# Kernel tuning notes

Measured on AMD Instinct MI355X. Metric: run time of the kernel, lower is better.

Reference implementation:

```python
"""Hybrid diffusion / flow-matching backbone: 4 layers of parallel head groups
(bidirectional RG-LRU | windowed GQA with sinks | bidirectional Mamba-2 SSD)
over a context prefix plus latent tokens, adaLN-modulated.

Inputs:  x (BATCH, SEQ, D_MODEL) latent tokens, c (BATCH, D_MODEL) conditioning,
         ctx (BATCH, CTX_LEN, D_MODEL) context tokens, c_ctx (D_MODEL,) context modulation,
         plus per-layer parameters stacked on a leading DEPTH axis.
Output:  (BATCH, SEQ, D_MODEL) latent stream after DEPTH layers.
"""
import jax, jax.numpy as jnp
from jax import lax
import numpy as np

D_MODEL = 2048
BATCH = 8
SEQ = 2048
DEPTH = 4

GRID_W = 64
CTX_LEN = 256
EPS = 1e-6

CONV_W = 4
CONV_LEFT = 2

LRU_WIDTH = D_MODEL // 2
LRU_BLOCKS = 16
LRU_BLOCK = LRU_WIDTH // LRU_BLOCKS
LRU_C = 8.0

HEAD_DIM = 128
ATT_HEADS = D_MODEL // 256
ATT_KV_HEADS = 2
ATT_GROUP = ATT_HEADS // ATT_KV_HEADS
ATT_WIDTH = ATT_HEADS * HEAD_DIM
KV_WIDTH = ATT_KV_HEADS * HEAD_DIM
WINDOW = 128
ATT_BLOCK = 128
ROPE_THETA = 10000.0

SSD_WIDTH = D_MODEL // 2
SSD_HEAD_DIM = 64
SSD_HEADS = SSD_WIDTH // SSD_HEAD_DIM
SSD_GROUPS = 2
SSD_HPG = SSD_HEADS // SSD_GROUPS
SSD_STATE = 128
SSD_CHUNK = 128
SSD_BC = SSD_GROUPS * SSD_STATE
SSD_CONV_CH = SSD_WIDTH + 2 * SSD_BC

MIX_WIDTH = LRU_WIDTH + ATT_WIDTH + SSD_WIDTH
IN_SIZES = (LRU_WIDTH, LRU_WIDTH, ATT_WIDTH, KV_WIDTH, KV_WIDTH, ATT_WIDTH, SSD_CONV_CH, SSD_WIDTH, SSD_HEADS)
IN_WIDTH = sum(IN_SIZES)


def rmsnorm(x, w):
    xf = x.astype(jnp.float32)
    y = xf * lax.rsqrt(jnp.mean(xf * xf, axis=-1, keepdims=True) + EPS)
    return (y * w.astype(jnp.float32)).astype(x.dtype)


def modulation(cond, ada_w, ada_b):
    m = jax.nn.silu(cond) @ ada_w + ada_b
    return jnp.split(m, 3, axis=-1)


def split_cols(p):
    idx, acc = [], 0
    for s in IN_SIZES[:-1]:
        acc += s
        idx.append(acc)
    return jnp.split(p, idx, axis=-1)


def dwconv_centred(x, w, b):
    ch = x.shape[-1]
    y = lax.conv_general_dilated(x, w[:, None, :], window_strides=(1,),
                                 padding=[(CONV_LEFT, CONV_W - 1 - CONV_LEFT)],
                                 dimension_numbers=('NWC', 'WIO', 'NWC'),
                                 feature_group_count=ch)
    return y + b


def maybe_flip(t, rev):
    return jnp.flip(t, axis=1) if rev else t


def rope_2d(n_lat):
    rows = n_lat // GRID_W
    row = jnp.repeat(jnp.arange(rows), GRID_W).astype(jnp.float32)
    col = jnp.tile(jnp.arange(GRID_W), rows).astype(jnp.float32)
    n_freq = HEAD_DIM // 4
    inv = ROPE_THETA ** (-jnp.arange(n_freq, dtype=jnp.float32) / n_freq)
    ang = jnp.concatenate([row[:, None] * inv, col[:, None] * inv], axis=-1)
    return jnp.cos(ang), jnp.sin(ang)


def apply_rope(x, cos, sin):
    x1, x2 = jnp.split(x, 2, axis=-1)
    c = cos[None, :, None, :].astype(x.dtype)
    s = sin[None, :, None, :].astype(x.dtype)
    return jnp.concatenate([x1 * c - x2 * s, x1 * s + x2 * c], axis=-1)


def linear_scan(a, b, reverse):
    def combine(l, r):
        al, bl = l
        ar, br = r
        return al * ar, ar * bl + br
    _, h = lax.associative_scan(combine, (a, b), axis=1, reverse=reverse)
    return h


def rglru_scan(xc, w_a, b_a, w_x, b_x, lam, h0, reverse):
    bsz, L, W = xc.shape
    xf = xc.astype(jnp.float32)
    xb = xf.reshape(bsz, L, LRU_BLOCKS, LRU_BLOCK)
    r = jax.nn.sigmoid(jnp.einsum('blhi,hij->blhj', xb, w_a.astype(jnp.float32)).reshape(bsz, L, W) + b_a)
    i = jax.nn.sigmoid(jnp.einsum('blhi,hij->blhj', xb, w_x.astype(jnp.float32)).reshape(bsz, L, W) + b_x)
    log_a = -LRU_C * r * jax.nn.softplus(-lam.astype(jnp.float32))
    a = jnp.exp(log_a)
    b = jnp.sqrt(-jnp.expm1(2.0 * log_a)) * (i * xf)
    first = L - 1 if reverse else 0
    b = b.at[:, first].add(a[:, first] * h0)
    h = linear_scan(a, b, reverse)
    h_last = h[:, 0] if reverse else h[:, -1]
    return h, h_last


def rglru_mixer(xc, xl, conv_w, conv_b, ga_w, ga_b, gx_w, gx_b, lam):
    xc = dwconv_centred(xc, conv_w, conv_b)
    xl = dwconv_centred(xl, conv_w, conv_b)
    bsz = xl.shape[0]
    outs_c, outs_l = [], []
    for d, rev in enumerate((False, True)):
        h0 = jnp.zeros((bsz, LRU_WIDTH), jnp.float32)
        h_c, hc_last = rglru_scan(xc, ga_w[d], ga_b[d], gx_w[d], gx_b[d], lam[d], h0, rev)
        h_l, _ = rglru_scan(xl, ga_w[d], ga_b[d], gx_w[d], gx_b[d], lam[d], hc_last, rev)
        outs_c.append(h_c)
        outs_l.append(h_l)
    return (outs_c[0] + outs_c[1]).astype(xc.dtype), (outs_l[0] + outs_l[1]).astype(xl.dtype)


def window_attention(qc, kc, vc, ql, kl, vl, sink):
    bsz, S = ql.shape[:2]
    C = kc.shape[1]
    nb = S // ATT_BLOCK
    scale = HEAD_DIM ** -0.5
    sink_f = sink.astype(jnp.float32).reshape(ATT_KV_HEADS, ATT_GROUP)
    qb = ql.reshape(bsz, nb, ATT_BLOCK, ATT_KV_HEADS, ATT_GROUP, HEAD_DIM)
    pad = ((0, 0), (ATT_BLOCK, ATT_BLOCK), (0, 0), (0, 0))
    kp = jnp.pad(kl, pad).reshape(bsz, nb + 2, ATT_BLOCK, ATT_KV_HEADS, HEAD_DIM)
    vp = jnp.pad(vl, pad).reshape(bsz, nb + 2, ATT_BLOCK, ATT_KV_HEADS, HEAD_DIM)
    kb = jnp.concatenate([kp[:, :-2], kp[:, 1:-1], kp[:, 2:]], axis=2)
    vb = jnp.concatenate([vp[:, :-2], vp[:, 1:-1], vp[:, 2:]], axis=2)
    s_lat = jnp.einsum('bnqkgd,bnjkd->bnkgqj', qb, kb).astype(jnp.float32) * scale
    s_ctx = jnp.einsum('bnqkgd,bckd->bnkgqc', qb, kc).astype(jnp.float32) * scale
    qpos = jnp.arange(nb)[:, None] * ATT_BLOCK + jnp.arange(ATT_BLOCK)[None]
    kpos = jnp.arange(nb)[:, None] * ATT_BLOCK - ATT_BLOCK + jnp.arange(3 * ATT_BLOCK)[None]
    rel = qpos[:, :, None] - kpos[:, None, :]
    valid = (jnp.abs(rel) <= WINDOW) & (kpos[:, None, :] >= 0) & (kpos[:, None, :] < S)
    s_lat = jnp.where(valid[None, :, None, None], s_lat, -jnp.inf)
    sink_l = jnp.broadcast_to(sink_f[None, None, :, :, None, None], s_lat.shape[:-1] + (1,))
    p = jax.nn.softmax(jnp.concatenate([s_lat, s_ctx, sink_l], axis=-1), axis=-1)
    nk = 3 * ATT_BLOCK
    p_lat = p[..., :nk].astype(vl.dtype)
    p_ctx = p[..., nk:nk + C].astype(vl.dtype)
    o_l = jnp.einsum('bnkgqj,bnjkd->bnqkgd', p_lat, vb) + jnp.einsum('bnkgqc,bckd->bnqkgd', p_ctx, vc)
    o_l = o_l.reshape(bsz, S, ATT_WIDTH)
    qcg = qc.reshape(bsz, C, ATT_KV_HEADS, ATT_GROUP, HEAD_DIM)
    s_cc = jnp.einsum('bqkgd,bckd->bkgqc', qcg, kc).astype(jnp.float32) * scale
    sink_c = jnp.broadcast_to(sink_f[None, :, :, None, None], s_cc.shape[:-1] + (1,))
    pc = jax.nn.softmax(jnp.concatenate([s_cc, sink_c], axis=-1), axis=-1)[..., :C].astype(vc.dtype)
    o_c = jnp.einsum('bkgqc,bckd->bqkgd', pc, vc).reshape(bsz, C, ATT_WIDTH)
    return o_c, o_l


def ssd_chunked(x, dt, A, Bm, Cm, h0):
    bsz, L = x.shape[:2]
    Q = SSD_CHUNK
    nc = L // Q
    G, R = SSD_GROUPS, SSD_HPG
    x = x.astype(jnp.float32).reshape(bsz, nc, Q, G, R, SSD_HEAD_DIM)
    dt = dt.reshape(bsz, nc, Q, G, R)
    Bm = Bm.astype(jnp.float32).reshape(bsz, nc, Q, G, SSD_STATE)
    Cm = Cm.astype(jnp.float32).reshape(bsz, nc, Q, G, SSD_STATE)
    Acs = jnp.cumsum(dt * A.reshape(G, R), axis=2)
    A_last = Acs[:, :, -1]
    seg = Acs[:, :, :, None] - Acs[:, :, None, :]
    tril = jnp.tril(jnp.ones((Q, Q), bool))[:, :, None, None]
    decay = jnp.exp(jnp.where(tril, seg, -jnp.inf))
    CB = jnp.einsum('bcign,bcjgn->bcijg', Cm, Bm)
    Wm = CB[..., None] * decay * dt[:, :, None]
    y_diag = jnp.einsum('bcijgr,bcjgrp->bcigrp', Wm, x)
    w_state = jnp.exp(A_last[:, :, None] - Acs) * dt
    states = jnp.einsum('bcjgn,bcjgrp->bcgrpn', Bm, x * w_state[..., None])
    def step(h, inp):
        dec, st = inp
        return jnp.exp(dec)[..., None, None] * h + st, h
    h_final, h_in = lax.scan(step, h0, (jnp.moveaxis(A_last, 1, 0), jnp.moveaxis(states, 1, 0)))
    h_in = jnp.moveaxis(h_in, 0, 1)
    y_off = jnp.einsum('bcign,bcgrpn->bcigrp', Cm, h_in) * jnp.exp(Acs)[..., None]
    y = (y_diag + y_off).reshape(bsz, L, SSD_HEADS, SSD_HEAD_DIM)
    return y, h_final


def ssd_prep(xbc, conv_w, conv_b):
    xbc = jax.nn.silu(dwconv_centred(xbc, conv_w, conv_b))
    xs, Bm, Cm = jnp.split(xbc, [SSD_WIDTH, SSD_WIDTH + SSD_BC], axis=-1)
    bsz, L = xs.shape[:2]
    return (xs.reshape(bsz, L, SSD_HEADS, SSD_HEAD_DIM),
            Bm.reshape(bsz, L, SSD_GROUPS, SSD_STATE),
            Cm.reshape(bsz, L, SSD_GROUPS, SSD_STATE))


def ssd_mixer(xbc_c, z_c, dt_c, xbc_l, z_l, dt_l, conv_w, conv_b, dt_bias, A_log, D_skip, norm_w):
    xc, Bc, Cc = ssd_prep(xbc_c, conv_w, conv_b)
    xl, Bl, Cl = ssd_prep(xbc_l, conv_w, conv_b)
    bsz = xl.shape[0]
    Df = D_skip.astype(jnp.float32)[:, None]
    y_c = Df * xc.astype(jnp.float32)
    y_l = Df * xl.astype(jnp.float32)
    for d, rev in enumerate((False, True)):
        A = -jnp.exp(A_log[d].astype(jnp.float32))
        dtc = jax.nn.softplus(dt_c.astype(jnp.float32) + dt_bias[d])
        dtl = jax.nn.softplus(dt_l.astype(jnp.float32) + dt_bias[d])
        h0 = jnp.zeros((bsz, SSD_GROUPS, SSD_HPG, SSD_HEAD_DIM, SSD_STATE), jnp.float32)
        yc_d, hc = ssd_chunked(maybe_flip(xc, rev), maybe_flip(dtc, rev), A,
                               maybe_flip(Bc, rev), maybe_flip(Cc, rev), h0)
        yl_d, _ = ssd_chunked(maybe_flip(xl, rev), maybe_flip(dtl, rev), A,
                              maybe_flip(Bl, rev), maybe_flip(Cl, rev), hc)
        y_c = y_c + maybe_flip(yc_d, rev)
        y_l = y_l + maybe_flip(yl_d, rev)
    y_c = y_c.reshape(bsz, -1, SSD_WIDTH).astype(xbc_c.dtype)
    y_l = y_l.reshape(bsz, -1, SSD_WIDTH).astype(xbc_l.dtype)
    return rmsnorm(y_c * jax.nn.silu(z_c), norm_w), rmsnorm(y_l * jax.nn.silu(z_l), norm_w)


def hybrid_layer(ctx_h, x, c, c_ctx, cos, sin, update_ctx,
                 norm_w, ada_w, ada_b, w_in,
                 lru_conv_w, lru_conv_b, lru_ga_w, lru_ga_b, lru_gx_w, lru_gx_b, lru_lambda,
                 att_q_norm, att_k_norm, att_sink,
                 ssd_conv_w, ssd_conv_b, ssd_dt_bias, ssd_A_log, ssd_D, ssd_norm_w, w_out):
    bsz, S = x.shape[:2]
    C = ctx_h.shape[1]
    shift_l, scale_l, gate_l = modulation(c, ada_w, ada_b)
    shift_c, scale_c, gate_c = modulation(c_ctx, ada_w, ada_b)
    u_l = rmsnorm(x, norm_w) * (1.0 + scale_l[:, None]) + shift_l[:, None]
    u_c = rmsnorm(ctx_h, norm_w) * (1.0 + scale_c) + shift_c
    lx_c, lg_c, q_c, k_c, v_c, ag_c, xbc_c, z_c, dt_c = split_cols(u_c @ w_in)
    lx_l, lg_l, q_l, k_l, v_l, ag_l, xbc_l, z_l, dt_l = split_cols(u_l @ w_in)
    lru_c, lru_l = rglru_mixer(lx_c, lx_l, lru_conv_w, lru_conv_b, lru_ga_w, lru_ga_b,
                               lru_gx_w, lru_gx_b, lru_lambda)
    qc = rmsnorm(q_c.reshape(bsz, C, ATT_HEADS, HEAD_DIM), att_q_norm)
    kc = rmsnorm(k_c.reshape(bsz, C, ATT_KV_HEADS, HEAD_DIM), att_k_norm)
    vc = v_c.reshape(bsz, C, ATT_KV_HEADS, HEAD_DIM)
    ql = apply_rope(rmsnorm(q_l.reshape(bsz, S, ATT_HEADS, HEAD_DIM), att_q_norm), cos, sin)
    kl = apply_rope(rmsnorm(k_l.reshape(bsz, S, ATT_KV_HEADS, HEAD_DIM), att_k_norm), cos, sin)
    vl = v_l.reshape(bsz, S, ATT_KV_HEADS, HEAD_DIM)
    att_c, att_l = window_attention(qc, kc, vc, ql, kl, vl, att_sink)
    ssd_c, ssd_l = ssd_mixer(xbc_c, z_c, dt_c, xbc_l, z_l, dt_l, ssd_conv_w, ssd_conv_b,
                             ssd_dt_bias, ssd_A_log, ssd_D, ssd_norm_w)
    mix_l = jnp.concatenate([lru_l * jax.nn.silu(lg_l), att_l * jax.nn.silu(ag_l), ssd_l], axis=-1)
    x_new = x + gate_l[:, None] * (mix_l @ w_out)
    if update_ctx:
        mix_c = jnp.concatenate([lru_c * jax.nn.silu(lg_c), att_c * jax.nn.silu(ag_c), ssd_c], axis=-1)
        ctx_h = ctx_h + gate_c * (mix_c @ w_out)
    return ctx_h, x_new


def setup_inputs(seed: int = 0) -> dict:
    key = jax.random.key(seed)
    ks = jax.random.split(key, 28)
    f32 = jnp.float32
    nrm = lambda k, shape, s: jax.random.normal(k, shape, f32) * s
    a0 = jax.random.uniform(ks[14], (DEPTH, 2, LRU_WIDTH), f32, 0.9, 0.999)
    s_gate = a0 ** (1.0 / LRU_C)
    lru_lambda = jnp.log(s_gate) - jnp.log1p(-s_gate)
    dt0 = jnp.exp(jax.random.uniform(ks[19], (DEPTH, 2, SSD_HEADS), f32, np.log(1e-3), np.log(1e-1)))
    ssd_dt_bias = dt0 + jnp.log(-jnp.expm1(-dt0))
    ssd_A_log = jnp.log(jax.random.uniform(ks[20], (DEPTH, 2, SSD_HEADS), f32, 1.0, 16.0))
    return {
        'x': nrm(ks[0], (BATCH, SEQ, D_MODEL), 1.0),
        'c': nrm(ks[1], (BATCH, D_MODEL), 1.0),
        'ctx': nrm(ks[2], (BATCH, CTX_LEN, D_MODEL), 1.0),
        'c_ctx': nrm(ks[3], (D_MODEL,), 1.0),
        'norm_w': 1.0 + nrm(ks[4], (DEPTH, D_MODEL), 0.02),
        'ada_w': nrm(ks[5], (DEPTH, D_MODEL, 3 * D_MODEL), 0.5 * D_MODEL ** -0.5),
        'ada_b': nrm(ks[6], (DEPTH, 3 * D_MODEL), 0.01),
        'w_in': nrm(ks[7], (DEPTH, D_MODEL, IN_WIDTH), D_MODEL ** -0.5),
        'lru_conv_w': nrm(ks[8], (DEPTH, CONV_W, LRU_WIDTH), CONV_W ** -0.5),
        'lru_conv_b': nrm(ks[9], (DEPTH, LRU_WIDTH), 0.01),
        'lru_ga_w': nrm(ks[10], (DEPTH, 2, LRU_BLOCKS, LRU_BLOCK, LRU_BLOCK), LRU_BLOCK ** -0.5),
        'lru_ga_b': nrm(ks[11], (DEPTH, 2, LRU_WIDTH), 0.01),
        'lru_gx_w': nrm(ks[12], (DEPTH, 2, LRU_BLOCKS, LRU_BLOCK, LRU_BLOCK), LRU_BLOCK ** -0.5),
        'lru_gx_b': nrm(ks[13], (DEPTH, 2, LRU_WIDTH), 0.01),
        'lru_lambda': lru_lambda,
        'att_q_norm': 1.0 + nrm(ks[15], (DEPTH, HEAD_DIM), 0.02),
        'att_k_norm': 1.0 + nrm(ks[16], (DEPTH, HEAD_DIM), 0.02),
        'att_sink': nrm(ks[17], (DEPTH, ATT_HEADS), 0.5),
        'ssd_conv_w': nrm(ks[18], (DEPTH, CONV_W, SSD_CONV_CH), CONV_W ** -0.5),
        'ssd_conv_b': nrm(ks[21], (DEPTH, SSD_CONV_CH), 0.01),
        'ssd_dt_bias': ssd_dt_bias,
        'ssd_A_log': ssd_A_log,
        'ssd_D': 1.0 + nrm(ks[22], (DEPTH, SSD_HEADS), 0.1),
        'ssd_norm_w': 1.0 + nrm(ks[23], (DEPTH, SSD_WIDTH), 0.02),
        'w_out': nrm(ks[24], (DEPTH, MIX_WIDTH, D_MODEL), MIX_WIDTH ** -0.5),
    }


def reference(x, c, ctx, c_ctx, norm_w, ada_w, ada_b, w_in,
              lru_conv_w, lru_conv_b, lru_ga_w, lru_ga_b, lru_gx_w, lru_gx_b, lru_lambda,
              att_q_norm, att_k_norm, att_sink,
              ssd_conv_w, ssd_conv_b, ssd_dt_bias, ssd_A_log, ssd_D, ssd_norm_w, w_out):
    cos, sin = rope_2d(x.shape[1])
    ctx_h = ctx
    for l in range(DEPTH):
        ctx_h, x = hybrid_layer(
            ctx_h, x, c, c_ctx, cos, sin, l < DEPTH - 1,
            norm_w[l], ada_w[l], ada_b[l], w_in[l],
            lru_conv_w[l], lru_conv_b[l], lru_ga_w[l], lru_ga_b[l], lru_gx_w[l], lru_gx_b[l], lru_lambda[l],
            att_q_norm[l], att_k_norm[l], att_sink[l],
            ssd_conv_w[l], ssd_conv_b[l], ssd_dt_bias[l], ssd_A_log[l], ssd_D[l], ssd_norm_w[l], w_out[l])
    return x
```

## Files before the change

kernel.hip:

```cpp
#include <hip/hip_runtime.h>
#include <hip/hip_cooperative_groups.h>
#include <cstdio>
#include <cstdint>
namespace cg = cooperative_groups;
#define DUP_X1A 0
#define DUP_X1B 0
#define DUP_ATT 0
#define DUP_X3A 0
#define DUP_X3B 0
#define DUP_G1 0
#define DUP_P0 0
#define DUP_NORM 0
#define DUP_SYNC 0
#define DUP_E1 0
#define DUP_SWEEP 0
#define DUP_STATES 0
#define DUP_FINAL 0
#define AMODE 0
#define FMODE 0
#define DUP_X1Q 0
#define DUP_ATTQ 0
#define DUP_X3Q 0

__device__ __forceinline__ int tidx() { int t = (int)threadIdx.x; asm volatile("" : "+v"(t)); return t; }

namespace pg8 {
#define PG8_LAS __attribute__((address_space(3)))
typedef unsigned short bf16_t;
typedef short bf16x8 __attribute__((ext_vector_type(8)));
typedef float f32x4 __attribute__((ext_vector_type(4)));
typedef unsigned u32x4 __attribute__((ext_vector_type(4)));
constexpr int BM = 256, BK = 64, HALF = 128, HTB = HALF * BK * 2  , STAGE_BYTES = 8 * HTB, NXCD = 8, WGM = 8;

__host__ __device__ __forceinline__ int lds_byte(int r, int c) { const int st = (r >> 4) * 2 + (c >> 5), rr = r & 15, cc = c & 31, ob = rr * 64 + cc * 2; return st * 1024 + (ob ^ (((ob >> 9) & 1) << 5)); }
__host__ __device__ __forceinline__ void stage_rc(int b, int& R, int& C) { const int st = b / 1024, sb = b % 1024, swz = sb ^ (((sb >> 9) & 1) << 5); R = (st >> 1) * 16 + swz / 64; C = (st & 1) * 32 + (swz % 64) / 2; }
__host__ __device__ __forceinline__ int perm32(int rho) { const int n = rho >> 4, i = rho & 15; return 8 * (i >> 2) + 4 * n + (i & 3); }

struct Unit { int pm, pn; };
struct Gemm { const bf16_t* A; const bf16_t* Bt; int M, N, K; };

struct Order {
    int nM, nN, nwg, G, c, skipctx;
    __device__ void init(int nM_, int nN_, int G_, int c_, int skip_) { nM = nM_; nN = nN_; nwg = nM * nN; G = G_; c = c_; skipctx = skip_; }
    __device__ bool next(int i, Unit& u) const {
        const long L = (long)i * G + c; if (L >= nwg) return false;
        int wgid = (int)L; { const int q = nwg / NXCD, r = nwg % NXCD, xcd = wgid % NXCD, off = wgid / NXCD; wgid = (xcd < r ? xcd * (q + 1) : r * (q + 1) + (xcd - r) * q) + off; }
        const int nig = WGM * nN, gid = wgid / nig, fm = gid * WGM, gsz = (nM - fm) < WGM ? (nM - fm) : WGM;
        int pm = fm + ((wgid % nig) % gsz); u.pn = (wgid % nig) / gsz;
        if (skipctx) pm = (pm >> 3) * 9 + 1 + (pm & 7);
        u.pm = pm; return true;
    }
    __device__ __forceinline__ void a_ready(const Unit&) const {}
    __device__ __forceinline__ void done(const Unit&) const {}
};
typedef __bf16 bf16x2_t __attribute__((ext_vector_type(2)));
typedef float f32x2_t __attribute__((ext_vector_type(2)));
__device__ __forceinline__ unsigned cvt_pk_bf16(float lo, float hi) { f32x2_t v = {lo, hi}; bf16x2_t b = __builtin_convertvector(v, bf16x2_t); return __builtin_bit_cast(unsigned, b); }

template <class Epi, class Sched>
__device__ __forceinline__ void gemm_phase(PG8_LAS unsigned char* lds, const Gemm g, const Sched& S, const Epi& E) {
    const int tid = tidx(), wid = __builtin_amdgcn_readfirstlane(tid >> 6), lane = tid & 63, wr = wid >> 2, wc = wid & 3, fr = lane & 15, fq = lane >> 4;
    const int K = g.K, nt = K / BK;
    unsigned voffA[2], voffB[2];
#pragma unroll
    for (int i = 0; i < 2; ++i) { int R, C; stage_rc(tid * 16 + i * 8192, R, C); const int Rb = Epi::PERM ? ((R & ~31) + perm32(R & 31)) : R;
        voffA[i] = (unsigned)(R * K + C) * 2u; voffB[i] = (unsigned)(Rb * K + C) * 2u; }
    const size_t kstep = (size_t)(BK * 2);
    const size_t hstep = (size_t)HALF * K * 2;
    const size_t tstep = 2 * hstep;
    const unsigned ldsw = (unsigned)wid * 1024u;
    const int aoff = lds_byte(wr * 64 + fr, fq * 8), boff = lds_byte(wc * 32 + fr, fq * 8);
#define PG8_SA(b, h) (((b) * 2 + (h)) * HTB)
#define PG8_SB(b, h) ((4 + (b) * 2 + (h)) * HTB)
#define PG8_STAGE(bufoff, gbase, voff) do { _Pragma("unroll") for (int _i = 0; _i < 2; ++_i) \
        __builtin_amdgcn_global_load_lds((const unsigned*)((const char*)(gbase) + (voff)[_i]), (PG8_LAS unsigned*)(lds + (bufoff) + ldsw + _i * 8192), 16, 0, 0); } while (0)
#define PG8_LDA(dst, b, h) do { _Pragma("unroll") for (int m = 0; m < 4; ++m) _Pragma("unroll") for (int k = 0; k < 2; ++k) dst[m][k] = *(const PG8_LAS bf16x8*)(lds + PG8_SA(b, h) + aoff + m * 2048 + k * 1024); } while (0)
#define PG8_LDB(dst, b, h) do { _Pragma("unroll") for (int n = 0; n < 2; ++n) _Pragma("unroll") for (int k = 0; k < 2; ++k) dst[n][k] = *(const PG8_LAS bf16x8*)(lds + PG8_SB(b, h) + boff + n * 2048 + k * 1024); } while (0)
#define PG8_MMA(ai, bj, At, Bt) do { __builtin_amdgcn_s_setprio(1); _Pragma("unroll") for (int m = 0; m < 4; ++m) _Pragma("unroll") for (int n = 0; n < 2; ++n) _Pragma("unroll") for (int k = 0; k < 2; ++k) \
        acc[ai][bj][m][n] = __builtin_amdgcn_mfma_f32_16x16x32_bf16(Bt[n][k], At[m][k], acc[ai][bj][m][n], 0, 0, 0); __builtin_amdgcn_s_setprio(0); } while (0)
#define PG8_WAIT_V(n) asm volatile("s_waitcnt vmcnt(" #n ")" ::: "memory")
#define PG8_WAIT_L(n) asm volatile("s_waitcnt lgkmcnt(" #n ")" ::: "memory")
#define PG8_BAR __builtin_amdgcn_s_barrier()
#define PG8_SCHED __builtin_amdgcn_sched_barrier(0)
    Unit cur, nxt; int ui = 0;
    if (!S.next(0, cur)) return;
    f32x4 acc[2][2][4][2];
#pragma unroll
    for (int a = 0; a < 2; ++a)
#pragma unroll
        for (int b = 0; b < 2; ++b)
#pragma unroll
            for (int m = 0; m < 4; ++m)
#pragma unroll
                for (int n = 0; n < 2; ++n) acc[a][b][m][n] = (f32x4){0.f, 0.f, 0.f, 0.f};
    bf16x8 At[4][2], B0[2][2], B1[2][2];
    const char* cA = (const char*)g.A + (size_t)cur.pm * tstep; const char* cB = (const char*)g.Bt + (size_t)cur.pn * tstep;
    S.a_ready(cur);
    PG8_STAGE(PG8_SB(0, 0), cB, voffB); PG8_STAGE(PG8_SA(0, 0), cA, voffA); PG8_STAGE(PG8_SB(0, 1), cB + hstep, voffB); PG8_STAGE(PG8_SA(0, 1), cA + hstep, voffA);
    if (wr == 1) PG8_BAR;
    PG8_WAIT_V(4); PG8_BAR;
    PG8_STAGE(PG8_SB(1, 0), cB + kstep, voffB); PG8_STAGE(PG8_SA(1, 0), cA + kstep, voffA); PG8_STAGE(PG8_SB(1, 1), cB + hstep + kstep, voffB);
    PG8_WAIT_V(6); PG8_BAR;
    for (;;) {
        const bool has_next = S.next(ui + 1, nxt);
        const char* nA = has_next ? (const char*)g.A + (size_t)nxt.pm * tstep : cA; const char* nB = has_next ? (const char*)g.Bt + (size_t)nxt.pn * tstep : cB;
        for (int t = 0; t < nt; t += 2) {
            const bool last = (t == nt - 2);
            const char* a1 = cA + (size_t)(t + 1) * kstep;
            const char* a2 = last ? nA : cA + (size_t)(t + 2) * kstep; const char* b2 = last ? nB : cB + (size_t)(t + 2) * kstep;
            const char* a3 = a2 + kstep; const char* b3 = b2 + kstep;
            if (last && has_next) S.a_ready(nxt);
            PG8_LDB(B0, 0, 0); PG8_SCHED; PG8_LDA(At, 0, 0); PG8_STAGE(PG8_SA(1, 1), a1 + hstep, voffA);
            PG8_WAIT_L(8); PG8_BAR; PG8_WAIT_L(0); PG8_MMA(0, 0, At, B0); PG8_BAR; PG8_SCHED;
            PG8_LDB(B1, 0, 1); PG8_STAGE(PG8_SB(0, 0), b2, voffB);
            PG8_BAR; PG8_WAIT_L(0); PG8_MMA(0, 1, At, B1); PG8_BAR;
            PG8_LDA(At, 0, 1); PG8_STAGE(PG8_SA(0, 0), a2, voffA);
            PG8_BAR; PG8_WAIT_L(0); PG8_MMA(1, 0, At, B0); PG8_BAR; PG8_SCHED;
            PG8_STAGE(PG8_SB(0, 1), b2 + hstep, voffB);
            PG8_WAIT_V(6); PG8_BAR; PG8_MMA(1, 1, At, B1); PG8_BAR;
            PG8_LDB(B0, 1, 0); PG8_SCHED; PG8_LDA(At, 1, 0); PG8_STAGE(PG8_SA(0, 1), a2 + hstep, voffA);
            PG8_WAIT_L(8); PG8_BAR; PG8_WAIT_L(0); PG8_MMA(0, 0, At, B0); PG8_BAR; PG8_SCHED;
            PG8_LDB(B1, 1, 1); PG8_STAGE(PG8_SB(1, 0), b3, voffB);
            PG8_BAR; PG8_WAIT_L(0); PG8_MMA(0, 1, At, B1); PG8_BAR;
            PG8_LDA(At, 1, 1); PG8_STAGE(PG8_SA(1, 0), a3, voffA);
            PG8_BAR; PG8_WAIT_L(0); PG8_MMA(1, 0, At, B0); PG8_BAR; PG8_SCHED;
            PG8_STAGE(PG8_SB(1, 1), b3 + hstep, voffB);
            PG8_WAIT_V(6); PG8_BAR; PG8_MMA(1, 1, At, B1); PG8_BAR;
        }
        if constexpr (!Epi::AFTER_DRAIN) { E(acc, cur, wr, wc, fr, fq); S.done(cur); }
        if (!has_next) break;
#pragma unroll
        for (int a = 0; a < 2; ++a)
#pragma unroll
            for (int b = 0; b < 2; ++b)
#pragma unroll
                for (int m = 0; m < 4; ++m)
#pragma unroll
                    for (int n = 0; n < 2; ++n) acc[a][b][m][n] = (f32x4){0.f, 0.f, 0.f, 0.f};
        cur = nxt; cA = nA; cB = nB; ++ui;
    }
    PG8_WAIT_V(0);
    if (wr == 0) PG8_BAR;
    PG8_BAR;
    if constexpr (Epi::AFTER_DRAIN) { E.fused(acc, cur, wr, wc, fr, fq, lds, wid, lane); S.done(cur); }
#undef PG8_SA
#undef PG8_SB
#undef PG8_STAGE
#undef PG8_LDA
#undef PG8_LDB
#undef PG8_MMA
#undef PG8_WAIT_V
#undef PG8_WAIT_L
#undef PG8_BAR
#undef PG8_SCHED
}
}

using pg8::bf16_t; using pg8::bf16x8; using pg8::f32x4; using pg8::cvt_pk_bf16;
typedef float f32x16 __attribute__((ext_vector_type(16)));
typedef float f32x8 __attribute__((ext_vector_type(8)));
typedef unsigned u32x2 __attribute__((ext_vector_type(2)));
typedef unsigned u32x4 __attribute__((ext_vector_type(4)));

constexpr int DM = 2048, TPB = 2304, NTOK = 18432, LDP = 7424, MIXW = 3072, NCH = 18;
constexpr int C_LX = 0, C_LG = 1024, C_Q = 2048, C_K = 3072, C_V = 3328, C_AG = 3584, C_XBC = 4608, C_Z = 6144, C_DT = 7168;
constexpr size_t SZ_WTIN = (size_t)4 * 7424 * 2048 * 2, SZ_WTOUT = (size_t)4 * 2048 * 3072 * 2, SZ_MOD = (size_t)4 * 9 * 6144 * 4, SZ_U = (size_t)NTOK * 2048 * 2,
                 SZ_P = (size_t)NTOK * LDP * 2, SZ_MIX = (size_t)NTOK * MIXW * 2, SZ_XB = (size_t)NTOK * 2048 * 4, SZ_ST = (size_t)8 * 2 * 18 * 16 * 8192 * 2,
                 SZ_AL = (size_t)8 * 2 * 18 * 16 * 4, SZ_SUM = (size_t)8 * 2 * 18 * 1024 * 4;
constexpr size_t OFF_WTIN = 0, OFF_WTOUT = OFF_WTIN + SZ_WTIN, OFF_MOD = OFF_WTOUT + SZ_WTOUT, OFF_U = OFF_MOD + SZ_MOD, OFF_P = OFF_U + SZ_U, OFF_MIX = OFF_P + SZ_P,
                 OFF_XB = OFF_MIX + SZ_MIX, OFF_ST = OFF_XB + SZ_XB, OFF_AL = OFF_ST + SZ_ST, OFF_SUMA = OFF_AL + SZ_AL, OFF_SUMB = OFF_SUMA + SZ_SUM, OFF_BAR = OFF_SUMB + SZ_SUM, OFF_SBC = OFF_BAR + 32768, OFF_SBT = OFF_SBC + (size_t)NTOK * 512 * 2, OFF_DTA = OFF_SBT + (size_t)8 * 18 * 2 * 16384 * 2,
                 OFF_ACS = OFF_DTA + (size_t)NTOK * 32 * 4, OFF_HINL = OFF_ACS + (size_t)NTOK * 32 * 4, OFF_GW = OFF_HINL + SZ_SUM, OFF_DTP = OFF_GW + (size_t)4 * 16 * 16384 * 2, OFF_VT = OFF_DTP + (size_t)NTOK * 16 * 4, WS_END = OFF_VT + (size_t)8 * 18 * 2 * 16384 * 2;
constexpr size_t OFF_LXC = OFF_U, OFF_SXT = OFF_U + (size_t)NTOK * 1024 * 2;
constexpr int LDS_BYTES = 131072 + 16;

struct Params {
    const float *x, *c, *ctx, *c_ctx, *norm_w, *ada_w, *ada_b, *w_in, *lru_conv_w, *lru_conv_b, *lru_ga_w, *lru_ga_b, *lru_gx_w, *lru_gx_b, *lru_lambda,
        *att_q_norm, *att_k_norm, *att_sink, *ssd_conv_w, *ssd_conv_b, *ssd_dt_bias, *ssd_A_log, *ssd_D, *ssd_norm_w, *w_out;
    float* out;
    unsigned char* ws;
};
#define WS_WTIN(p) ((bf16_t*)((p).ws + OFF_WTIN))
#define WS_WTOUT(p) ((bf16_t*)((p).ws + OFF_WTOUT))
#define WS_MOD(p) ((float*)((p).ws + OFF_MOD))
#define WS_U(p) ((bf16_t*)((p).ws + OFF_U))
#define WS_P(p) ((bf16_t*)((p).ws + OFF_P))
#define WS_MIX(p) ((bf16_t*)((p).ws + OFF_MIX))
#define WS_XB(p) ((float*)((p).ws + OFF_XB))
#define WS_ST(p) ((bf16_t*)((p).ws + OFF_ST))
#define WS_AL(p) ((float*)((p).ws + OFF_AL))
#define WS_SUMA(p) ((float*)((p).ws + OFF_SUMA))
#define WS_SUMB(p) ((float*)((p).ws + OFF_SUMB))
#define WS_LXC(p) ((bf16_t*)((p).ws + OFF_LXC))
#define WS_SXT(p) ((bf16_t*)((p).ws + OFF_SXT))
#define WS_SBC(p) ((bf16_t*)((p).ws + OFF_SBC))
#define WS_SBT(p) ((bf16_t*)((p).ws + OFF_SBT))
#define WS_DTA(p) ((float*)((p).ws + OFF_DTA))
#define WS_ACS(p) ((float*)((p).ws + OFF_ACS))
#define WS_HINL(p) ((float*)((p).ws + OFF_HINL))
#define WS_GW(p) ((bf16_t*)((p).ws + OFF_GW))
#define WS_DTP(p) ((float*)((p).ws + OFF_DTP))
#define WS_VT(p) ((bf16_t*)((p).ws + OFF_VT))

__device__ __forceinline__ float bf2f(bf16_t v) { return __uint_as_float(((unsigned)v) << 16); }
__device__ __forceinline__ bf16_t f2bf(float f) { return (bf16_t)(cvt_pk_bf16(f, 0.f) & 0xffffu); }
__device__ __forceinline__ float siluf(float v) { return v * __builtin_amdgcn_rcpf(1.f + __expf(-v)); }
__device__ __forceinline__ float sigmf(float v) { return __builtin_amdgcn_rcpf(1.f + __expf(-v)); }
__device__ __forceinline__ float softplusf(float v) { return v > 20.f ? v : log1pf(__expf(v)); }
__device__ __forceinline__ float wave_sum(float v) {
#pragma unroll
    for (int o = 1; o < 64; o <<= 1) v += __shfl_xor(v, o);
    return v;
}
__device__ __forceinline__ f32x8 unpack8(const u32x4 w) {
    f32x8 f;
    f[0] = __uint_as_float(w.x << 16); f[1] = __uint_as_float(w.x & 0xffff0000u); f[2] = __uint_as_float(w.y << 16); f[3] = __uint_as_float(w.y & 0xffff0000u);
    f[4] = __uint_as_float(w.z << 16); f[5] = __uint_as_float(w.z & 0xffff0000u); f[6] = __uint_as_float(w.w << 16); f[7] = __uint_as_float(w.w & 0xffff0000u);
    return f;
}
__device__ __forceinline__ u32x4 pack8(const f32x8 f) { u32x4 w; w.x = cvt_pk_bf16(f[0], f[1]); w.y = cvt_pk_bf16(f[2], f[3]); w.z = cvt_pk_bf16(f[4], f[5]); w.w = cvt_pk_bf16(f[6], f[7]); return w; }
__device__ __forceinline__ void lds_barrier() { asm volatile("s_waitcnt lgkmcnt(0)" ::: "memory"); __builtin_amdgcn_s_barrier(); asm volatile("" ::: "memory"); }
__device__ __forceinline__ int chunk_at(int d, int pos) { return d == 0 ? pos : (pos < 2 ? 1 - pos : 19 - pos); }
__device__ __forceinline__ int pos_of(int d, int c) { return d == 0 ? c : (c < 2 ? 1 - c : 19 - c); }
__device__ __forceinline__ int rowmap32(int reg, int lane) { return (reg & 3) + 8 * (reg >> 2) + 4 * (lane >> 5); }

template <int K> __device__ __forceinline__ void mm32(f32x16& acc, const bf16_t* A, int lda, const bf16_t* B, int ldb, int lane) {
    const bf16_t* pa = A + (lane & 31) * lda + 8 * (lane >> 5);
    const bf16_t* pb = B + (lane & 31) * ldb + 8 * (lane >> 5);
#pragma unroll
    for (int k = 0; k < K; k += 16) {
        const bf16x8 a = *(const bf16x8*)(pa + k);
        const bf16x8 b = *(const bf16x8*)(pb + k);
        acc = __builtin_amdgcn_mfma_f32_32x32x16_bf16(a, b, acc, 0, 0, 0);
    }
}

template <int NC, bool SILU, bool TRANS>
__device__ __forceinline__ void stage_conv_tile(bf16_t* dst, int ld, const bf16_t* Pb, int t0, int col0, const float* cw, int CS, const float* cb, int tid) {
    constexpr int CG = NC / 8;
    const int lo = t0 < 256 ? 0 : 256, hi = t0 < 256 ? 256 : TPB;
    for (int idx = tid; idx < 128 * CG; idx += 512) {
        int cgi, tl;
        if (TRANS) { tl = idx & 127; cgi = idx >> 7; } else { cgi = idx % CG; tl = idx / CG; }
        const int t = t0 + tl;
        const f32x4 b0 = *(const f32x4*)(cb + cgi * 8), b1 = *(const f32x4*)(cb + cgi * 8 + 4);
        f32x8 acc; acc[0] = b0.x; acc[1] = b0.y; acc[2] = b0.z; acc[3] = b0.w; acc[4] = b1.x; acc[5] = b1.y; acc[6] = b1.z; acc[7] = b1.w;
#pragma unroll
        for (int k = 0; k < 4; ++k) {
            const int tt = t - 2 + k;
            if (tt >= lo && tt < hi) {
                const f32x8 v = unpack8(*(const u32x4*)(Pb + (size_t)tt * LDP + col0 + cgi * 8));
                const f32x4 w0 = *(const f32x4*)(cw + k * CS + cgi * 8), w1 = *(const f32x4*)(cw + k * CS + cgi * 8 + 4);
                acc[0] += w0.x * v[0]; acc[1] += w0.y * v[1]; acc[2] += w0.z * v[2]; acc[3] += w0.w * v[3];
                acc[4] += w1.x * v[4]; acc[5] += w1.y * v[5]; acc[6] += w1.z * v[6]; acc[7] += w1.w * v[7];
            }
        }
        if (SILU) {
#pragma unroll
            for (int e = 0; e < 8; ++e) acc[e] = siluf(acc[e]);
        }
        if (TRANS) {
#pragma unroll
            for (int e = 0; e < 8; ++e) dst[(cgi * 8 + e) * ld + tl] = f2bf(acc[e]);
        } else {
            *(u32x4*)(dst + tl * ld + cgi * 8) = pack8(acc);
        }
    }
}

__device__ __forceinline__ void transpose_item(const float* W, int K, int N, int nblk, bf16_t* WT, float* scr, int item, int lane) {
    const int kb = item / nblk, nb = item % nblk, k0 = 64 * kb, n0 = 32 * nb;
    const int c4 = lane & 7, r8 = lane >> 3, n = n0 + c4 * 4;
    f32x4 tv[8];
#pragma unroll
    for (int i = 0; i < 8; ++i) tv[i] = (n < N) ? *(const f32x4*)(W + (size_t)(k0 + i * 8 + r8) * N + n) : (f32x4){0.f, 0.f, 0.f, 0.f};
#pragma unroll
    for (int i = 0; i < 8; ++i) { float* d = scr + (i * 8 + r8) * 33 + c4 * 4; d[0] = tv[i].x; d[1] = tv[i].y; d[2] = tv[i].z; d[3] = tv[i].w; }
    asm volatile("s_waitcnt lgkmcnt(0)" ::: "memory");
    const int c = lane & 7;
#pragma unroll
    for (int j = 0; j < 4; ++j) {
        const int nn = (lane >> 3) + 8 * j; const float* s = scr + (8 * c) * 33 + nn;
        u32x4 o; o.x = cvt_pk_bf16(s[0 * 33], s[1 * 33]); o.y = cvt_pk_bf16(s[2 * 33], s[3 * 33]); o.z = cvt_pk_bf16(s[4 * 33], s[5 * 33]); o.w = cvt_pk_bf16(s[6 * 33], s[7 * 33]);
        *(u32x4*)(WT + (size_t)(n0 + nn) * K + k0 + 8 * c) = o;
    }
    asm volatile("s_waitcnt lgkmcnt(0)" ::: "memory");
}

__device__ __forceinline__ void phase0(const Params& p, unsigned char* shm, int G) {
    const int tid = tidx(), lane = tid & 63, wave = tid >> 6;
    float* sf = (float*)shm;
    float* MOD = WS_MOD(p);
    for (int item = blockIdx.x; item < 96; item += G) {
        const int l = item / 24, cgp = item % 24;
        __syncthreads();
        for (int idx = tid; idx < 9 * 2048; idx += 512) { const int r = idx >> 11, k = idx & 2047; const float v = r < 8 ? p.c[r * 2048 + k] : p.c_ctx[k]; sf[idx] = siluf(v); }
        __syncthreads();
        f32x4 acc[9];
#pragma unroll
        for (int r = 0; r < 9; ++r) acc[r] = (f32x4){0.f, 0.f, 0.f, 0.f};
        const float* wp = p.ada_w + ((size_t)l * 2048 + wave * 256) * 6144 + cgp * 256 + lane * 4;
#pragma unroll 16
        for (int kk = 0; kk < 256; ++kk) {
            const f32x4 wv = *(const f32x4*)(wp + (size_t)kk * 6144);
            const int k = wave * 256 + kk;
#pragma unroll
            for (int r = 0; r < 9; ++r) { const float s = sf[r * 2048 + k]; acc[r] += wv * s; }
        }
        __syncthreads();
#pragma unroll
        for (int r = 0; r < 9; ++r) *(f32x4*)(sf + (wave * 9 + r) * 256 + lane * 4) = acc[r];
        __syncthreads();
        for (int idx = tid; idx < 9 * 256; idx += 512) {
            const int r = idx >> 8, col = idx & 255; float s = p.ada_b[l * 6144 + cgp * 256 + col];
#pragma unroll
            for (int w = 0; w < 8; ++w) s += sf[(w * 9 + r) * 256 + col];
            MOD[(size_t)(l * 9 + r) * 6144 + cgp * 256 + col] = s;
        }
    }
    __syncthreads();
    float* scr = sf + wave * (64 * 33);
    const int gw = blockIdx.x * 8 + wave, NGW = G * 8;
    constexpr int I_IN = 32 * 232, I_OUT = 48 * 64;
    for (int it = gw; it < 4 * (I_IN + I_OUT); it += NGW) {
        if (it < 4 * I_IN) { const int l = it / I_IN, r = it % I_IN; transpose_item(p.w_in + (size_t)l * 2048 * 7184, 2048, 7184, 232, WS_WTIN(p) + (size_t)l * 7424 * 2048, scr, r, lane); }
        else { const int it2 = it - 4 * I_IN, l = it2 / I_OUT, r = it2 % I_OUT; transpose_item(p.w_out + (size_t)l * 3072 * 2048, 3072, 2048, 64, WS_WTOUT(p) + (size_t)l * 2048 * 3072, scr, r, lane); }
    }
    for (int idx = (int)blockIdx.x * 512 + tid; idx < 4 * 16 * 16384; idx += G * 512) {
        const int i = idx & 63, o = (idx >> 6) & 63, gate = (idx >> 12) & 1, d = (idx >> 13) & 1, j = (idx >> 14) & 15, l = idx >> 18;
        const float* w = gate ? p.lru_gx_w : p.lru_ga_w;
        WS_GW(p)[idx] = f2bf(w[(size_t)((l * 2 + d) * 16 + j) * 4096 + i * 64 + o]);
    }
}

__device__ __forceinline__ const float* xrow_src(const Params& p, int l, int row) {
    const int b = row / TPB, t = row % TPB;
    if (l == 0) return t < 256 ? p.ctx + ((size_t)b * 256 + t) * DM : p.x + ((size_t)b * 2048 + (t - 256)) * DM;
    return WS_XB(p) + (size_t)row * DM;
}
__device__ __forceinline__ void norm_phase(const Params& p, int l, int G) {
    const int lane = tidx() & 63, wave = tidx() >> 6;
    bf16_t* U = WS_U(p);
    for (int row = blockIdx.x * 8 + wave; row < NTOK; row += G * 8) {
        const int b = row / TPB, t = row % TPB;
        const float* src = xrow_src(p, l, row);
        const float* md = WS_MOD(p) + (size_t)(l * 9 + (t < 256 ? 8 : b)) * 6144;
        f32x4 v[8]; float ss = 0.f;
#pragma unroll
        for (int j = 0; j < 8; ++j) { v[j] = *(const f32x4*)(src + 4 * lane + 256 * j); ss += v[j].x * v[j].x + v[j].y * v[j].y + v[j].z * v[j].z + v[j].w * v[j].w; }
        ss = wave_sum(ss);
        const float rstd = rsqrtf(ss * (1.f / 2048.f) + 1e-6f);
#pragma unroll
        for (int j = 0; j < 8; ++j) {
            const int col = 4 * lane + 256 * j;
            const f32x4 nw = *(const f32x4*)(p.norm_w + l * 2048 + col), sh = *(const f32x4*)(md + col), sc = *(const f32x4*)(md + 2048 + col);
            const f32x4 y = v[j] * rstd * nw * (sc + 1.f) + sh;
            u32x2 w; w.x = cvt_pk_bf16(y.x, y.y); w.y = cvt_pk_bf16(y.z, y.w);
            *(u32x2*)(U + (size_t)row * DM + col) = w;
        }
    }
}

struct EpiG1 {
    static constexpr bool PERM = false, AFTER_DRAIN = false;
    bf16_t* P;
    __device__ __forceinline__ void operator()(const f32x4 (&acc)[2][2][4][2], const pg8::Unit& u, int wr, int wc, int fr, int fq) const {
        const int row0 = u.pm * 256 + wr * 64 + fr, col0 = u.pn * 256 + wc * 32 + 4 * fq;
#pragma unroll
        for (int ai = 0; ai < 2; ++ai)
#pragma unroll
            for (int m = 0; m < 4; ++m) { bf16_t* rowp = P + (size_t)(row0 + ai * 128 + m * 16) * LDP + col0;
#pragma unroll
                for (int bj = 0; bj < 2; ++bj)
#pragma unroll
                    for (int n = 0; n < 2; ++n) { const f32x4 v = acc[ai][bj][m][n]; u32x2 w; w.x = cvt_pk_bf16(v.x, v.y); w.y = cvt_pk_bf16(v.z, v.w); *(u32x2*)(rowp + bj * 128 + n * 16) = w; } }
    }
};
struct EpiG2 {
    static constexpr bool PERM = false, AFTER_DRAIN = false;
    Params p; int l;
    __device__ __forceinline__ void operator()(const f32x4 (&acc)[2][2][4][2], const pg8::Unit& u, int wr, int wc, int fr, int fq) const {
        const int row0 = u.pm * 256 + wr * 64 + fr, col0 = u.pn * 256 + wc * 32 + 4 * fq;
#pragma unroll
        for (int ai = 0; ai < 2; ++ai)
#pragma unroll
            for (int m = 0; m < 4; ++m) {
                const int row = row0 + ai * 128 + m * 16, b = row / TPB, t = row % TPB;
                if (l == 3 && t < 256) continue;
                const float* xo = xrow_src(p, l, row);
                float* dst = (l == 3) ? p.out + ((size_t)b * 2048 + (t - 256)) * DM : WS_XB(p) + (size_t)row * DM;
                const float* gt = WS_MOD(p) + (size_t)(l * 9 + (t < 256 ? 8 : b)) * 6144 + 4096;
#pragma unroll
                for (int bj = 0; bj < 2; ++bj)
#pragma unroll
                    for (int n = 0; n < 2; ++n) { const int col = col0 + bj * 128 + n * 16; const f32x4 xv = *(const f32x4*)(xo + col), g = *(const f32x4*)(gt + col); *(f32x4*)(dst + col) = xv + g * acc[ai][bj][m][n]; }
            }
    }
};

__device__ __forceinline__ void qkprep_row(const Params& p, int l, int row, int lane) {
    const int t = row % TPB;
    bf16_t* rp = WS_P(p) + (size_t)row * LDP;
    float cs = 1.f, sn = 0.f;
    if (t >= 256) {
        const int s = t - 256, rr = s >> 6, cc = s & 63, f = lane & 31;
        const float inv = exp2f(-(float)f * (13.287712379549449f / 32.f));
        const float ang = (float)(lane < 32 ? rr : cc) * inv;
        cs = __cosf(ang); sn = __sinf(ang);
    }
#pragma unroll
    for (int slot = 0; slot < 10; ++slot) {
        const int col = slot < 8 ? C_Q + slot * 128 : C_K + (slot - 8) * 128;
        const float* w = slot < 8 ? p.att_q_norm + l * 128 : p.att_k_norm + l * 128;
        const float v1 = bf2f(rp[col + lane]), v2 = bf2f(rp[col + 64 + lane]);
        const float ss = wave_sum(v1 * v1 + v2 * v2);
        const float rstd = rsqrtf(ss * (1.f / 128.f) + 1e-6f);
        const float y1 = v1 * rstd * w[lane], y2 = v2 * rstd * w[64 + lane];
        float o1 = y1 * cs - y2 * sn, o2 = y1 * sn + y2 * cs;
        if (slot < 8) { o1 *= 0.08838834764831845f; o2 *= 0.08838834764831845f; }
        rp[col + lane] = f2bf(o1); rp[col + 64 + lane] = f2bf(o2);
    }
}

template <int D>
__device__ __forceinline__ void lru_sweep_item(const Params& p, int l, int item, unsigned char* shm) {
    const int tid = tidx(), lane = tid & 63, wave = tid >> 6, ch = tid & 63, seg = tid >> 6;
    const int j = item & 15, b = item >> 4;
    bf16_t* sX = (bf16_t*)shm; bf16_t* sW = (bf16_t*)(shm + 18432);
    float* sA = (float*)(shm + 36864); float* sB = (float*)(shm + 69632); float* sSA = (float*)(shm + 102400); float* sSB = (float*)(shm + 104448);
    bf16_t* sOut = (bf16_t*)(shm + 106496);
    const int mi = wave & 3, nj = wave >> 2, cl = nj * 32 + (lane & 31), cgl = j * 64 + cl;
    const float ba = p.lru_ga_b[(l * 2 + D) * 1024 + cgl], bx = p.lru_gx_b[(l * 2 + D) * 1024 + cgl], sp = softplusf(-p.lru_lambda[(l * 2 + D) * 1024 + cgl]);
    lds_barrier();
    {
        u32x4 wr2[2];
#pragma unroll
        for (int k = 0; k < 2; ++k) { const int idx = tid + k * 512; wr2[k] = *(const u32x4*)(WS_GW(p) + (size_t)(l * 16 + j) * 16384 + D * 8192 + idx * 8); }
#pragma unroll
        for (int k = 0; k < 2; ++k) { const int idx = tid + k * 512; *(u32x4*)(sW + (idx >> 3) * 72 + (idx & 7) * 8) = wr2[k]; }
    }
    u32x4 xr[2], lgr[2], hfr[2];
    {
        const size_t tok0 = (size_t)b * TPB + chunk_at(D, 0) * 128;
#pragma unroll
        for (int k = 0; k < 2; ++k) {
            const int idx = tid + k * 512;
            xr[k] = *(const u32x4*)(WS_LXC(p) + (tok0 + (idx >> 3)) * 1024 + j * 64 + (idx & 7) * 8);
            if (D == 1) { lgr[k] = *(const u32x4*)(WS_P(p) + (tok0 + (idx >> 3)) * LDP + C_LG + j * 64 + (idx & 7) * 8); hfr[k] = *(const u32x4*)(WS_MIX(p) + (tok0 + (idx >> 3)) * MIXW + j * 64 + (idx & 7) * 8); }
        }
    }
    float carry = 0.f;
#pragma unroll 1
    for (int pos = 0; pos < NCH; ++pos) {
        const size_t tok0 = (size_t)b * TPB + chunk_at(D, pos) * 128;
#pragma unroll
        for (int k = 0; k < 2; ++k) { const int idx = tid + k * 512; *(u32x4*)(sX + (idx >> 3) * 72 + (idx & 7) * 8) = xr[k]; }
        u32x4 lgc[2], hfc[2];
        if (D == 1) { lgc[0] = lgr[0]; lgc[1] = lgr[1]; hfc[0] = hfr[0]; hfc[1] = hfr[1]; }
        if (pos + 1 < NCH) {
            const size_t tokn = (size_t)b * TPB + chunk_at(D, pos + 1) * 128;
#pragma unroll
            for (int k = 0; k < 2; ++k) {
                const int idx = tid + k * 512;
                xr[k] = *(const u32x4*)(WS_LXC(p) + (tokn + (idx >> 3)) * 1024 + j * 64 + (idx & 7) * 8);
                if (D == 1) { lgr[k] = *(const u32x4*)(WS_P(p) + (tokn + (idx >> 3)) * LDP + C_LG + j * 64 + (idx & 7) * 8); hfr[k] = *(const u32x4*)(WS_MIX(p) + (tokn + (idx >> 3)) * MIXW + j * 64 + (idx & 7) * 8); }
            }
        }
        lds_barrier();
        {
            f32x16 ga, gx;
#pragma unroll
            for (int r = 0; r < 16; ++r) { ga[r] = 0.f; gx[r] = 0.f; }
            mm32<64>(ga, sX + mi * 32 * 72, 72, sW + (nj * 32) * 72, 72, lane);
            mm32<64>(gx, sX + mi * 32 * 72, 72, sW + (64 + nj * 32) * 72, 72, lane);
#pragma unroll
            for (int r = 0; r < 16; ++r) {
                const int tl = mi * 32 + rowmap32(r, lane);
                const float rg = sigmf(ga[r] + ba), ig = sigmf(gx[r] + bx);
                const float a = __expf(-8.f * rg * sp), mult = __builtin_amdgcn_sqrtf(fmaxf(1.f - a * a, 0.f));
                const float xv = bf2f(sX[tl * 72 + cl]);
                sA[tl * 64 + cl] = a; sB[tl * 64 + cl] = mult * ig * xv;
            }
        }
        lds_barrier();
        {
            float A = 1.f, Bc = 0.f;
#pragma unroll
            for (int q = 0; q < 16; ++q) { const int tl = seg * 16 + (D == 0 ? q : 15 - q); const float a = sA[tl * 64 + ch], bb = sB[tl * 64 + ch]; A = a * A; Bc = a * Bc + bb; }
            sSA[seg * 64 + ch] = A; sSB[seg * 64 + ch] = Bc;
        }
        lds_barrier();
        {
            float h = carry, cn = carry;
            const int myord = D == 0 ? seg : 7 - seg;
#pragma unroll
            for (int s = 0; s < 8; ++s) { const int sg = D == 0 ? s : 7 - s; const float a = sSA[sg * 64 + ch], bb = sSB[sg * 64 + ch]; cn = a * cn + bb; if (s < myord) h = cn; }
            carry = cn;
#pragma unroll
            for (int q = 0; q < 16; ++q) { const int tl = seg * 16 + (D == 0 ? q : 15 - q); h = sA[tl * 64 + ch] * h + sB[tl * 64 + ch]; sOut[tl * 72 + ch] = f2bf(h); }
        }
        lds_barrier();
#pragma unroll
        for (int k = 0; k < 2; ++k) {
            const int idx = tid + k * 512, rr = idx >> 3, ck = idx & 7;
            const u32x4 hv = *(const u32x4*)(sOut + rr * 72 + ck * 8);
            bf16_t* dst = WS_MIX(p) + (tok0 + rr) * MIXW + j * 64 + ck * 8;
            if (D == 0) *(u32x4*)dst = hv;
            else {
                const f32x8 a = unpack8(hv), f = unpack8(hfc[k]), g = unpack8(lgc[k]);
                f32x8 o;
#pragma unroll
                for (int e = 0; e < 8; ++e) o[e] = (a[e] + f[e]) * siluf(g[e]);
                *(u32x4*)dst = pack8(o);
            }
        }
    }
}

__device__ __forceinline__ void prep_elem(const Params& p, int l, int G) {
    const int gt = (int)blockIdx.x * 512 + tidx(), NT = G * 512;
    constexpr int NI = NTOK * 192, U = 3;
    for (int base = gt; base < NI; base += NT * U) {
        u32x4 raw[U][4];
#pragma unroll
        for (int u = 0; u < U; ++u) {
            const int idx = base + u * NT;
            if (idx < NI) {
                const int tok = idx / 192, cgi = idx % 192, b = tok / TPB, t = tok % TPB;
                const int lo = t < 256 ? 0 : 256, hi = t < 256 ? 256 : TPB;
                const int col = cgi < 128 ? C_LX + cgi * 8 : C_XBC + 1024 + (cgi - 128) * 8;
                const bf16_t* src = WS_P(p) + (size_t)b * TPB * LDP + col;
#pragma unroll
                for (int k = 0; k < 4; ++k) { const int tt = t - 2 + k; raw[u][k] = (tt >= lo && tt < hi) ? *(const u32x4*)(src + (size_t)tt * LDP) : (u32x4){0u, 0u, 0u, 0u}; }
            }
        }
#pragma unroll
        for (int u = 0; u < U; ++u) {
            const int idx = base + u * NT;
            if (idx < NI) {
                const int tok = idx / 192, cgi = idx % 192;
                int CS; const float *cw, *cb; bf16_t* dst; bool act;
                if (cgi < 128) { cw = p.lru_conv_w + l * 4096 + cgi * 8; CS = 1024; cb = p.lru_conv_b + l * 1024 + cgi * 8; act = false; dst = WS_LXC(p) + (size_t)tok * 1024 + cgi * 8; }
                else { const int c2 = (cgi - 128) * 8; cw = p.ssd_conv_w + l * 6144 + 1024 + c2; CS = 1536; cb = p.ssd_conv_b + l * 1536 + 1024 + c2; act = true; dst = WS_SBC(p) + (size_t)tok * 512 + c2; }
                const f32x4 b0 = *(const f32x4*)cb, b1 = *(const f32x4*)(cb + 4);
                f32x8 acc; acc[0] = b0.x; acc[1] = b0.y; acc[2] = b0.z; acc[3] = b0.w; acc[4] = b1.x; acc[5] = b1.y; acc[6] = b1.z; acc[7] = b1.w;
#pragma unroll
                for (int k = 0; k < 4; ++k) {
                    const f32x8 v = unpack8(raw[u][k]);
                    const f32x4 w0 = *(const f32x4*)(cw + k * CS), w1 = *(const f32x4*)(cw + k * CS + 4);
                    acc[0] += w0.x * v[0]; acc[1] += w0.y * v[1]; acc[2] += w0.z * v[2]; acc[3] += w0.w * v[3];
                    acc[4] += w1.x * v[4]; acc[5] += w1.y * v[5]; acc[6] += w1.z * v[6]; acc[7] += w1.w * v[7];
                }
                if (act) {
#pragma unroll
                    for (int e = 0; e < 8; ++e) acc[e] = siluf(acc[e]);
                }
                *(u32x4*)dst = pack8(acc);
            }
        }
    }
}
__device__ __forceinline__ void prep_tile_item(const Params& p, int l, int item, unsigned char* shm) {
    const int tid = tidx();
    const int t24 = item % 24, bc = item / 24, c = bc % NCH, b = bc / NCH, t0 = c * 128;
    const bf16_t* Pb = WS_P(p) + (size_t)b * TPB * LDP;
    bf16_t* sT = (bf16_t*)shm;
    int col0, ch0 = 0; bf16_t* dst; const bool conv = t24 < 20;
    if (t24 < 16) { ch0 = t24 * 64; col0 = C_XBC + ch0; dst = WS_SXT(p) + ((size_t)((b * 18 + c) * 16 + t24)) * 8192; }
    else if (t24 < 20) { const int q = t24 - 16, g = q >> 1, nh = q & 1; ch0 = 1024 + g * 128 + nh * 64; col0 = C_XBC + ch0; dst = WS_SBT(p) + ((size_t)((b * 18 + c) * 2 + g)) * 16384 + (size_t)nh * 64 * 128; }
    else { const int q = t24 - 20, kh = q >> 1, dh = q & 1; col0 = C_V + kh * 128 + dh * 64; dst = WS_VT(p) + ((size_t)((b * 18 + c) * 2 + kh)) * 16384 + (size_t)dh * 64 * 128; }
    const int lo = t0 < 256 ? 0 : 256, hi = t0 < 256 ? 256 : TPB;
    const float* cw = p.ssd_conv_w + l * 6144 + ch0; const float* cb = p.ssd_conv_b + l * 1536 + ch0;
    u32x4 raw[2][4];
#pragma unroll
    for (int k = 0; k < 2; ++k) {
        const int idx = tid + k * 512, cgi = idx & 7, t = t0 + (idx >> 3);
        if (conv) {
#pragma unroll
            for (int q = 0; q < 4; ++q) { const int tt = t - 2 + q; raw[k][q] = (tt >= lo && tt < hi) ? *(const u32x4*)(Pb + (size_t)tt * LDP + col0 + cgi * 8) : (u32x4){0u, 0u, 0u, 0u}; }
        } else raw[k][2] = *(const u32x4*)(Pb + (size_t)t * LDP + col0 + cgi * 8);
    }
    lds_barrier();
#pragma unroll
    for (int k = 0; k < 2; ++k) {
        const int idx = tid + k * 512, cgi = idx & 7, tl = idx >> 3;
        f32x8 acc;
        if (conv) {
            const f32x4 b0 = *(const f32x4*)(cb + cgi * 8), b1 = *(const f32x4*)(cb + cgi * 8 + 4);
            acc[0] = b0.x; acc[1] = b0.y; acc[2] = b0.z; acc[3] = b0.w; acc[4] = b1.x; acc[5] = b1.y; acc[6] = b1.z; acc[7] = b1.w;
#pragma unroll
            for (int q = 0; q < 4; ++q) {
                const f32x8 v = unpack8(raw[k][q]);
                const f32x4 w0 = *(const f32x4*)(cw + q * 1536 + cgi * 8), w1 = *(const f32x4*)(cw + q * 1536 + cgi * 8 + 4);
                acc[0] += w0.x * v[0]; acc[1] += w0.y * v[1]; acc[2] += w0.z * v[2]; acc[3] += w0.w * v[3];
                acc[4] += w1.x * v[4]; acc[5] += w1.y * v[5]; acc[6] += w1.z * v[6]; acc[7] += w1.w * v[7];
            }
#pragma unroll
            for (int e = 0; e < 8; ++e) acc[e] = siluf(acc[e]);
        } else acc = unpack8(raw[k][2]);
#pragma unroll
        for (int e = 0; e < 8; ++e) sT[(cgi * 8 + e) * 130 + tl] = f2bf(acc[e]);
    }
    lds_barrier();
#pragma unroll
    for (int k = 0; k < 2; ++k) {
        const int idx = tid + k * 512, r = idx >> 4, ck = idx & 15;
        const unsigned* sp = (const unsigned*)(sT + r * 130 + ck * 8);
        u32x4 o; o.x = sp[0]; o.y = sp[1]; o.z = sp[2]; o.w = sp[3];
        *(u32x4*)(dst + r * 128 + ck * 8) = o;
    }
}
__device__ __forceinline__ void prep_dt_item(const Params& p, int l, int item) {
    const int tid = tidx();
    const int c = item % NCH, b = item / NCH;
    const int col32 = tid >> 4, h = col32 >> 1, d = col32 & 1, lane16 = tid & 15, seg = d == 0 ? lane16 : 15 - lane16;
    const float A = -__expf(p.ssd_A_log[(l * 2 + d) * 16 + h]), bias = p.ssd_dt_bias[(l * 2 + d) * 16 + h];
    const float* src = WS_DTP(p) + ((size_t)b * TPB + c * 128) * 16 + h;
    float dtv[8], cs[8], run = 0.f;
    float rawv[8];
#pragma unroll
    for (int q = 0; q < 8; ++q) { const int j = seg * 8 + (d == 0 ? q : 7 - q); rawv[q] = src[j * 16]; }
#pragma unroll
    for (int q = 0; q < 8; ++q) { dtv[q] = softplusf(rawv[q] + bias); run += dtv[q] * A; cs[q] = run; }
    float incl = run;
#pragma unroll
    for (int off = 1; off < 16; off <<= 1) { const float v = __shfl_up(incl, off, 16); if (lane16 >= off) incl += v; }
    const float excl = incl - run;
    float* dta = WS_DTA(p) + ((size_t)(b * 18 + c) * 128) * 32 + col32;
    float* acs = WS_ACS(p) + ((size_t)(b * 18 + c) * 128) * 32 + col32;
#pragma unroll
    for (int q = 0; q < 8; ++q) { const int j = seg * 8 + (d == 0 ? q : 7 - q); dta[j * 32] = dtv[q]; acs[j * 32] = cs[q] + excl; }
    if (lane16 == 15) WS_AL(p)[((b * 2 + d) * 18 + c) * 16 + h] = incl;
}
__device__ __forceinline__ void ssd_states_item(const Params& p, int l, int item, unsigned char* shm) {
    const int tid = tidx(), lane = tid & 63, wave = tid >> 6;
    const int g = item & 1, bc = item >> 1, c = bc % NCH, b = bc / NCH;
    bf16_t* sBT = (bf16_t*)shm; bf16_t* sXw = (bf16_t*)(shm + 34816);
    float* sDt = (float*)(shm + 69632); float* sAcs = (float*)(shm + 77824); bf16_t* sO = (bf16_t*)(shm + 86016); float* sWg = (float*)(shm + 120832);
    const bf16_t* xt = WS_SXT(p) + ((size_t)((b * 18 + c) * 16 + g * 8)) * 8192;
    const bf16_t* btp = WS_SBT(p) + ((size_t)((b * 18 + c) * 2 + g)) * 16384;
    lds_barrier();
    {
        const size_t o = ((size_t)(b * 18 + c) * 128 + (tid >> 2)) * 32 + g * 16 + (tid & 3) * 4;
        const f32x4 vdt = *(const f32x4*)(WS_DTA(p) + o), vac = *(const f32x4*)(WS_ACS(p) + o);
        u32x4 bt[4];
#pragma unroll
        for (int k = 0; k < 4; ++k) { const int idx = tid + k * 512; bt[k] = *(const u32x4*)(btp + (idx >> 4) * 128 + (idx & 15) * 8); }
        *(f32x4*)(sDt + (tid >> 2) * 16 + (tid & 3) * 4) = vdt; *(f32x4*)(sAcs + (tid >> 2) * 16 + (tid & 3) * 4) = vac;
#pragma unroll
        for (int k = 0; k < 4; ++k) { const int idx = tid + k * 512; *(u32x4*)(sBT + (idx >> 4) * 136 + (idx & 15) * 8) = bt[k]; }
    }
    u32x4 xr[2];
#pragma unroll
    for (int k = 0; k < 2; ++k) { const int idx = tid + k * 512; xr[k] = *(const u32x4*)(xt + (idx >> 4) * 128 + (idx & 15) * 8); }
    lds_barrier();
#pragma unroll
    for (int k = 0; k < 4; ++k) { const int idx = tid + k * 512, jj = idx >> 4, col = idx & 15; const float al = (col & 1) == 0 ? sAcs[127 * 16 + col] : sAcs[col]; sWg[col * 128 + jj] = __expf(al - sAcs[jj * 16 + col]) * sDt[jj * 16 + col]; }
#pragma unroll 1
    for (int hh = 0; hh < 8; ++hh) {
        const int h = g * 8 + hh;
        u32x4 xn[2] = {xr[0], xr[1]};
        if (hh < 7) {
#pragma unroll
            for (int k = 0; k < 2; ++k) { const int idx = tid + k * 512; xn[k] = *(const u32x4*)(xt + (size_t)(hh + 1) * 8192 + (idx >> 4) * 128 + (idx & 15) * 8); }
        }
        lds_barrier();
#pragma unroll
        for (int k = 0; k < 2; ++k) {
            const int idx = tid + k * 512, pp = idx >> 4, j8 = (idx & 15) * 8;
            const f32x8 xv = unpack8(xr[k]);
#pragma unroll
            for (int d = 0; d < 2; ++d) {
                const f32x4 w0 = *(const f32x4*)(sWg + (hh * 2 + d) * 128 + j8), w1 = *(const f32x4*)(sWg + (hh * 2 + d) * 128 + j8 + 4);
                f32x8 o;
                o[0] = xv[0] * w0.x; o[1] = xv[1] * w0.y; o[2] = xv[2] * w0.z; o[3] = xv[3] * w0.w; o[4] = xv[4] * w1.x; o[5] = xv[5] * w1.y; o[6] = xv[6] * w1.z; o[7] = xv[7] * w1.w;
                *(u32x4*)(sXw + d * 8704 + pp * 136 + j8) = pack8(o);
            }
        }
        lds_barrier();
        const int mi = wave & 1, nj = wave >> 1;
#pragma unroll
        for (int d = 0; d < 2; ++d) {
            f32x16 acc;
#pragma unroll
            for (int r = 0; r < 16; ++r) acc[r] = 0.f;
            mm32<128>(acc, sXw + d * 8704 + mi * 32 * 136, 136, sBT + nj * 32 * 136, 136, lane);
#pragma unroll
            for (int r = 0; r < 16; ++r) sO[d * 8704 + (mi * 32 + rowmap32(r, lane)) * 136 + nj * 32 + (lane & 31)] = f2bf(acc[r]);
        }
        lds_barrier();
#pragma unroll
        for (int d = 0; d < 2; ++d) {
            bf16_t* base = WS_ST(p) + ((size_t)((b * 2 + d) * 18 + c) * 16 + h) * 8192;
#pragma unroll
            for (int k = 0; k < 2; ++k) { const int idx = tid + k * 512; *(u32x4*)(base + idx * 8) = *(const u32x4*)(sO + d * 8704 + (idx >> 4) * 136 + (idx & 15) * 8); }
        }
        xr[0] = xn[0]; xr[1] = xn[1];
    }
}
__device__ __forceinline__ void ssd_recur_item(const Params& p, int item) {
    const int tid = tidx();
    const int d = item & 1, h = (item >> 1) & 15, b = item >> 5;
    u32x4 s0[NCH], s1[NCH]; float ev[NCH];
#pragma unroll
    for (int pos = 0; pos < NCH; ++pos) {
        const int c = chunk_at(d, pos);
        const bf16_t* ptr = WS_ST(p) + ((size_t)((b * 2 + d) * 18 + c) * 16 + h) * 8192 + tid * 16;
        s0[pos] = *(const u32x4*)ptr; s1[pos] = *(const u32x4*)(ptr + 8);
        ev[pos] = WS_AL(p)[((b * 2 + d) * 18 + c) * 16 + h];
    }
    f32x8 h0, h1;
#pragma unroll
    for (int e = 0; e < 8; ++e) { h0[e] = 0.f; h1[e] = 0.f; }
#pragma unroll
    for (int pos = 0; pos < NCH; ++pos) {
        const int c = chunk_at(d, pos);
        bf16_t* ptr = WS_ST(p) + ((size_t)((b * 2 + d) * 18 + c) * 16 + h) * 8192 + tid * 16;
        *(u32x4*)ptr = pack8(h0); *(u32x4*)(ptr + 8) = pack8(h1);
        const float e = __expf(ev[pos]);
        h0 = h0 * e + unpack8(s0[pos]); h1 = h1 * e + unpack8(s1[pos]);
    }
}
template <int MODE>
__device__ __forceinline__ void ssd_final_item(const Params& p, int l, int item, unsigned char* shm) {
    const int tid = tidx(), lane = tid & 63, wave = tid >> 6;
    const int g = item & 1, bc = item >> 1, c = bc % NCH, b = bc / NCH, t0 = c * 128;
    const size_t tok0 = (size_t)b * TPB + t0;
    bf16_t* sC = (bf16_t*)shm; bf16_t* sBW = (bf16_t*)(shm + 34816); bf16_t* sXT = (bf16_t*)(shm + 69632); bf16_t* sH = (bf16_t*)(shm + 87040);
    float* sDt = (float*)(shm + 104448); float* sAcs = (float*)(shm + 112640);
    bf16_t* sY = sBW;
    const bf16_t* xt = WS_SXT(p) + ((size_t)((b * 18 + c) * 16 + g * 8)) * 8192;
    const bf16_t* zt = WS_P(p) + tok0 * LDP + C_Z + g * 512;
    const bf16_t* hin0 = WS_ST(p) + ((size_t)((b * 2 + 0) * 18 + c) * 16 + g * 8) * 8192;
    const bf16_t* hin1 = WS_ST(p) + ((size_t)((b * 2 + 1) * 18 + c) * 16 + g * 8) * 8192;
    lds_barrier();
    u32x4 xr[2], zr[2], h0r[2];
    {
        const size_t o = ((size_t)(b * 18 + c) * 128 + (tid >> 2)) * 32 + g * 16 + (tid & 3) * 4;
        const f32x4 vdt = *(const f32x4*)(WS_DTA(p) + o), vac = *(const f32x4*)(WS_ACS(p) + o);
        u32x4 cr[4], br[4];
#pragma unroll
        for (int k = 0; k < 4; ++k) { const int idx = tid + k * 512; const bf16_t* s = WS_SBC(p) + (tok0 + (idx >> 4)) * 512 + g * 128 + (idx & 15) * 8; br[k] = *(const u32x4*)s; cr[k] = *(const u32x4*)(s + 256); }
#pragma unroll
        for (int k = 0; k < 2; ++k) {
            const int idx = tid + k * 512;
            xr[k] = *(const u32x4*)(xt + (idx >> 4) * 128 + (idx & 15) * 8);
            zr[k] = *(const u32x4*)(zt + (size_t)(idx >> 3) * LDP + (idx & 7) * 8);
            h0r[k] = *(const u32x4*)(hin0 + idx * 8);
        }
        *(f32x4*)(sDt + (tid >> 2) * 16 + (tid & 3) * 4) = vdt; *(f32x4*)(sAcs + (tid >> 2) * 16 + (tid & 3) * 4) = vac;
#pragma unroll
        for (int k = 0; k < 4; ++k) { const int idx = tid + k * 512; *(u32x4*)(sC + (idx >> 4) * 136 + (idx & 15) * 8) = cr[k]; *(u32x4*)(sBW + (idx >> 4) * 136 + (idx & 15) * 8) = br[k]; }
    }
    lds_barrier();
    const int cmi = wave >> 1, cnj0 = (wave & 1) * 2;
    f32x16 cb0, cb1;
#pragma unroll
    for (int r = 0; r < 16; ++r) { cb0[r] = 0.f; cb1[r] = 0.f; }
    mm32<128>(cb0, sC + cmi * 32 * 136, 136, sBW + cnj0 * 32 * 136, 136, lane);
    mm32<128>(cb1, sC + cmi * 32 * 136, 136, sBW + (cnj0 + 1) * 32 * 136, 136, lane);
    const int ymi = wave & 3, ynj = wave >> 2;
#pragma unroll 1
    for (int hh = 0; hh < 8; ++hh) {
        const int h = g * 8 + hh;
        lds_barrier();
#pragma unroll
        for (int k = 0; k < 2; ++k) { const int idx = tid + k * 512; *(u32x4*)(sXT + (idx >> 4) * 136 + (idx & 15) * 8) = xr[k]; *(u32x4*)(sH + (idx >> 4) * 136 + (idx & 15) * 8) = h0r[k]; }
        u32x4 h1r[2];
#pragma unroll
        for (int k = 0; k < 2; ++k) h1r[k] = *(const u32x4*)(hin1 + (size_t)hh * 8192 + (tid + k * 512) * 8);
        f32x16 yacc;
#pragma unroll
        for (int r = 0; r < 16; ++r) yacc[r] = 0.f;
#pragma unroll 1
        for (int d = 0; d < 2; ++d) {
            const int col = hh * 2 + d;
            if (d == 1) {
                lds_barrier();
#pragma unroll
                for (int k = 0; k < 2; ++k) { const int idx = tid + k * 512; *(u32x4*)(sH + (idx >> 4) * 136 + (idx & 15) * 8) = h1r[k]; }
            }
            if (MODE < 2) {
                float aci[16];
#pragma unroll
                for (int r = 0; r < 16; ++r) aci[r] = sAcs[(cmi * 32 + rowmap32(r, lane)) * 16 + col];
#pragma unroll
                for (int tt = 0; tt < 2; ++tt) {
                    const int jg = (cnj0 + tt) * 32 + (lane & 31);
                    const float acj = sAcs[jg * 16 + col], dtj = sDt[jg * 16 + col];
                    const int dj0 = jg - cmi * 32 - 4 * (lane >> 5), dj = d == 0 ? dj0 : -dj0;
#pragma unroll
                    for (int r = 0; r < 16; ++r) {
                        const int ro = (r & 3) + 8 * (r >> 2);
                        const int sd = d == 0 ? dj - ro : dj + ro;
                        float arg = aci[r] - acj; arg = sd <= 0 ? arg : -INFINITY;
                        const float cbv = tt == 0 ? cb0[r] : cb1[r];
                        sBW[(cmi * 32 + rowmap32(r, lane)) * 136 + jg] = f2bf(cbv * __expf(arg) * dtj);
                    }
                }
            }
            lds_barrier();
            f32x16 ad, ao;
#pragma unroll
            for (int r = 0; r < 16; ++r) { ad[r] = 0.f; ao[r] = 0.f; }
            if (MODE < 3) { mm32<128>(ad, sBW + ymi * 32 * 136, 136, sXT + ynj * 32 * 136, 136, lane);
            mm32<128>(ao, sC + ymi * 32 * 136, 136, sH + ynj * 32 * 136, 136, lane); }
#pragma unroll
            for (int r = 0; r < 16; ++r) { const int ig = ymi * 32 + rowmap32(r, lane); yacc[r] += ad[r] + __expf(sAcs[ig * 16 + col]) * ao[r]; }
            if (d == 0 && hh < 7) {
#pragma unroll
                for (int k = 0; k < 2; ++k) {
                    const int idx = tid + k * 512;
                    xr[k] = *(const u32x4*)(xt + (size_t)(hh + 1) * 8192 + (idx >> 4) * 128 + (idx & 15) * 8);
                    h0r[k] = *(const u32x4*)(hin0 + (size_t)(hh + 1) * 8192 + idx * 8);
                }
            }
        }
        const float Dh = p.ssd_D[l * 16 + h];
        const int pl = ynj * 32 + (lane & 31);
#pragma unroll
        for (int r = 0; r < 16; ++r) { const int ig = ymi * 32 + rowmap32(r, lane); yacc[r] += Dh * bf2f(sXT[pl * 136 + ig]); }
        lds_barrier();
#pragma unroll
        for (int r = 0; r < 16; ++r) { const int ig = ymi * 32 + rowmap32(r, lane); sY[ig * 72 + pl] = f2bf(yacc[r]); }
        lds_barrier();
#pragma unroll
        for (int k = 0; k < 2; ++k) {
            const int idx = tid + k * 512, rr = idx >> 3, pk = idx & 7;
            const f32x8 yv = unpack8(*(const u32x4*)(sY + rr * 72 + pk * 8)), zv = unpack8(zr[k]);
            f32x8 o;
#pragma unroll
            for (int e = 0; e < 8; ++e) o[e] = yv[e] * siluf(zv[e]);
            if (MODE < 1) *(u32x4*)(WS_MIX(p) + (tok0 + rr) * MIXW + 2048 + h * 64 + pk * 8) = pack8(o); else asm volatile("" :: "v"(o[0]), "v"(o[7]));
        }
        if (hh < 7) {
#pragma unroll
            for (int k = 0; k < 2; ++k) { const int idx = tid + k * 512; zr[k] = *(const u32x4*)(zt + (size_t)(idx >> 3) * LDP + (hh + 1) * 64 + (idx & 7) * 8); }
        }
    }
}
__device__ __forceinline__ void ssd_norm_phase(const Params& p, int l, int G) {
    const int lane = tidx() & 63, wave = tidx() >> 6;
    for (int row = blockIdx.x * 8 + wave; row < NTOK; row += G * 8) {
        bf16_t* rp = WS_MIX(p) + (size_t)row * MIXW + 2048;
        f32x8 v0 = unpack8(*(const u32x4*)(rp + lane * 8)), v1 = unpack8(*(const u32x4*)(rp + 512 + lane * 8));
        float ss = 0.f;
#pragma unroll
        for (int e = 0; e < 8; ++e) ss += v0[e] * v0[e] + v1[e] * v1[e];
        ss = wave_sum(ss);
        const float rstd = rsqrtf(ss * (1.f / 1024.f) + 1e-6f);
        const float* nw = p.ssd_norm_w + l * 1024;
#pragma unroll
        for (int e = 0; e < 8; ++e) { v0[e] = v0[e] * rstd * nw[lane * 8 + e]; v1[e] = v1[e] * rstd * nw[512 + lane * 8 + e]; }
        *(u32x4*)(rp + lane * 8) = pack8(v0); *(u32x4*)(rp + 512 + lane * 8) = pack8(v1);
    }
}

template <int MODE>
__device__ __forceinline__ void attn_item(const Params& p, int l, int item, unsigned char* shm) {
    const int tid = tidx(), lane = tid & 63, wave = tid >> 6, fr = lane & 15, fq = lane >> 4;
    const int hq = item & 7, bq = item >> 3, qblk = bq % NCH, b = bq / NCH, kh = hq >> 2;
    const bf16_t* P = WS_P(p);
    bf16_t* sK = (bf16_t*)shm; bf16_t* sVT = (bf16_t*)(shm + 34816); bf16_t* sPw = (bf16_t*)(shm + 69632) + wave * (16 * 136);
    const size_t tokq0 = (size_t)b * TPB + qblk * 128;
    bf16x8 aq[4];
#pragma unroll
    for (int kk = 0; kk < 4; ++kk) aq[kk] = *(const bf16x8*)(P + (tokq0 + wave * 16 + fr) * LDP + C_Q + hq * 128 + kk * 32 + 8 * fq);
    float m[4], ls[4]; f32x4 O[8];
    const float sink = p.att_sink[l * 8 + hq];
#pragma unroll
    for (int r = 0; r < 4; ++r) { m[r] = sink; ls[r] = 1.f; }
#pragma unroll
    for (int nd = 0; nd < 8; ++nd) O[nd] = (f32x4){0.f, 0.f, 0.f, 0.f};
    const int nlat = qblk - 2;
    const int kb_lo = nlat - 1 < 0 ? 0 : nlat - 1, kb_hi = nlat + 1 > 15 ? 15 : nlat + 1;
    const int ntl = qblk < 2 ? 2 : 2 + (kb_hi - kb_lo + 1);
    u32x4 kr[4], vr[4];
    const bf16_t* vtb = WS_VT(p) + ((size_t)(b * 18) * 2 + kh) * 16384;
    {
        const bf16_t* kbase = P + ((size_t)b * TPB) * LDP + C_K + kh * 128;
#pragma unroll
        for (int k = 0; k < 4; ++k) { const int idx = tid + k * 512; kr[k] = *(const u32x4*)(kbase + (size_t)(idx >> 4) * LDP + (idx & 15) * 8); vr[k] = *(const u32x4*)(vtb + idx * 8); }
    }
    for (int ti = 0; ti < ntl; ++ti) {
        const bool masked = ti >= 2; const int kb = kb_lo + (ti - 2);
        lds_barrier();
#pragma unroll
        for (int k = 0; k < 4; ++k) {
            const int idx = tid + k * 512;
            *(u32x4*)(sK + (idx >> 4) * 136 + (idx & 15) * 8) = kr[k];
            *(u32x4*)(sVT + (idx >> 4) * 136 + (idx & 15) * 8) = vr[k];
        }
        if (ti + 1 < ntl) {
            const int tn = ti + 1, t0n = tn < 2 ? tn * 128 : 256 + (kb_lo + (tn - 2)) * 128;
            const bf16_t* kbase = P + ((size_t)b * TPB + t0n) * LDP + C_K + kh * 128;
            const bf16_t* vtn = vtb + (size_t)(t0n >> 7) * 32768;
#pragma unroll
            for (int k = 0; k < 4; ++k) { const int idx = tid + k * 512; kr[k] = *(const u32x4*)(kbase + (size_t)(idx >> 4) * LDP + (idx & 15) * 8); vr[k] = *(const u32x4*)(vtn + idx * 8); }
        }
        lds_barrier();
        f32x4 s[8];
#pragma unroll
        for (int nt = 0; nt < 8; ++nt) {
            s[nt] = (f32x4){0.f, 0.f, 0.f, 0.f};
#pragma unroll
            for (int kk = 0; kk < 4; ++kk) if (MODE < 4) { const bf16x8 bk = *(const bf16x8*)(sK + (nt * 16 + fr) * 136 + kk * 32 + 8 * fq); s[nt] = __builtin_amdgcn_mfma_f32_16x16x32_bf16(aq[kk], bk, s[nt], 0, 0, 0); }
        }
        if (masked) {
#pragma unroll
            for (int nt = 0; nt < 8; ++nt)
#pragma unroll
                for (int r = 0; r < 4; ++r) { const int rel = (nlat * 128 + wave * 16 + fq * 4 + r) - (kb * 128 + nt * 16 + fr); if (rel > 128 || rel < -128) s[nt][r] = -INFINITY; }
        }
        float alpha[4] = {1.f, 1.f, 1.f, 1.f};
        if (MODE < 3) {
#pragma unroll
        for (int r = 0; r < 4; ++r) {
            float mx = s[0][r];
#pragma unroll
            for (int nt = 1; nt < 8; ++nt) mx = fmaxf(mx, s[nt][r]);
            mx = fmaxf(mx, __shfl_xor(mx, 1)); mx = fmaxf(mx, __shfl_xor(mx, 2)); mx = fmaxf(mx, __shfl_xor(mx, 4)); mx = fmaxf(mx, __shfl_xor(mx, 8));
            const float mn = fmaxf(m[r], mx);
            alpha[r] = __expf(m[r] - mn); m[r] = mn;
            float rs = 0.f;
#pragma unroll
            for (int nt = 0; nt < 8; ++nt) { const float pv = __expf(s[nt][r] - mn); s[nt][r] = pv; rs += pv; }
            rs += __shfl_xor(rs, 1); rs += __shfl_xor(rs, 2); rs += __shfl_xor(rs, 4); rs += __shfl_xor(rs, 8);
            ls[r] = ls[r] * alpha[r] + rs;
        }
        }
#pragma unroll
        for (int nd = 0; nd < 8; ++nd) { O[nd].x *= alpha[0]; O[nd].y *= alpha[1]; O[nd].z *= alpha[2]; O[nd].w *= alpha[3]; }
#pragma unroll
        for (int nt = 0; nt < 8; ++nt)
#pragma unroll
            for (int r = 0; r < 4; ++r) if (MODE < 2) sPw[(fq * 4 + r) * 136 + nt * 16 + fr] = f2bf(s[nt][r]);
        asm volatile("s_waitcnt lgkmcnt(0)" ::: "memory");
#pragma unroll
        for (int kk = 0; kk < 4; ++kk) if (MODE < 2) {
            const bf16x8 ap = *(const bf16x8*)(sPw + fr * 136 + kk * 32 + 8 * fq);
#pragma unroll
            for (int nd = 0; nd < 8; ++nd) { const bf16x8 bv = *(const bf16x8*)(sVT + (nd * 16 + fr) * 136 + kk * 32 + 8 * fq); O[nd] = __builtin_amdgcn_mfma_f32_16x16x32_bf16(ap, bv, O[nd], 0, 0, 0); }
        }
    }
    u32x4 agr[4];
#pragma unroll
    for (int k = 0; k < 4; ++k) { const int idx = tid + k * 512; agr[k] = *(const u32x4*)(P + (tokq0 + (idx >> 4)) * LDP + C_AG + hq * 128 + (idx & 15) * 8); }
    lds_barrier();
#pragma unroll
    for (int r = 0; r < 4; ++r) {
        const float il = __builtin_amdgcn_rcpf(ls[r]);
#pragma unroll
        for (int nd = 0; nd < 8; ++nd) sK[(wave * 16 + fq * 4 + r) * 136 + nd * 16 + fr] = f2bf(O[nd][r] * il);
    }
    lds_barrier();
#pragma unroll
    for (int k = 0; k < 4; ++k) {
        const int idx = tid + k * 512, rr = idx >> 4, ck = idx & 15;
        const f32x8 ov = unpack8(*(const u32x4*)(sK + rr * 136 + ck * 8)), gv = unpack8(agr[k]);
        f32x8 o;
#pragma unroll
        for (int e = 0; e < 8; ++e) o[e] = ov[e] * siluf(gv[e]);
        if (MODE < 1) *(u32x4*)(WS_MIX(p) + (tokq0 + rr) * MIXW + 1024 + hq * 128 + ck * 8) = pack8(o); else asm volatile("" :: "v"(o[0]), "v"(o[7]));
    }
}


#define XB_TMO      128
#define XB_XCNT(j)  (256  + 64 * (j))
#define XB_XSUB(j)  (1280 + 64 * (j))
#define XB_XGEN(j)  (2304 + 64 * (j))
#define XB_TOP      3328
#define XB_TOPGEN   3392
#define XCD_BAR_WORDS 3456
#define XB_SPIN_CAP (1u << 18)
#define LAS __attribute__((address_space(3)))
__device__ __forceinline__ unsigned xb_ld(unsigned* p)              { return __hip_atomic_load(p, __ATOMIC_RELAXED, __HIP_MEMORY_SCOPE_AGENT); }
__device__ __forceinline__ unsigned xb_add(unsigned* p, unsigned v) { return __hip_atomic_fetch_add(p, v, __ATOMIC_RELAXED, __HIP_MEMORY_SCOPE_AGENT); }
__device__ __forceinline__ unsigned xb_xcc_id() { return (unsigned)__builtin_amdgcn_s_getreg((3 << 11) | 20) & 0xFu; }
#define XB_SPIN(cond, bar) do { unsigned _sp = 0; while (cond) { __builtin_amdgcn_s_sleep(1); \
    if ((++_sp & 255u) == 0u) { if (xb_ld(&(bar)[XB_TMO])) break; if (_sp > XB_SPIN_CAP) { atomicAdd(&(bar)[XB_TMO], 1u); break; } } } } while (0)
struct XcdBarrier { unsigned* bar; unsigned x; volatile LAS unsigned* st; };
__device__ __forceinline__ XcdBarrier xcd_barrier_post(unsigned* bar, volatile LAS unsigned* st) {
    XcdBarrier b; b.bar = bar; b.x = xb_xcc_id(); b.st = st;
    if (threadIdx.x == 0) (void)xb_add(&bar[XB_XCNT(b.x)], 1u);
    return b;
}
__device__ __forceinline__ void xcd_barrier_complete(unsigned* bar, unsigned x, unsigned& nloc, unsigned& nx) {
    const unsigned G = gridDim.x * gridDim.y * gridDim.z;
    unsigned sum, cnt, mine, sp = 0u;
    for (;;) {
        sum = 0u; cnt = 0u; mine = 0u;
#pragma unroll
        for (unsigned j = 0; j < 16; ++j) { const unsigned c = xb_ld(&bar[XB_XCNT(j)]); sum += c; cnt += (c > 0u) ? 1u : 0u; mine = (j == x) ? c : mine; }
        if (sum == G) break;
        __builtin_amdgcn_s_sleep(1);
        if ((++sp & 255u) == 0u) { if (xb_ld(&bar[XB_TMO])) break; if (sp > XB_SPIN_CAP) { atomicAdd(&bar[XB_TMO], 1u); break; } }
    }
    nloc = mine > 0u ? mine : 1u; nx = cnt > 0u ? cnt : 1u;
}
__device__ __forceinline__ void xcd_barrier(const XcdBarrier& b) {
    asm volatile("s_waitcnt vmcnt(0)" ::: "memory");
    __syncthreads();
    if (threadIdx.x == 0) {
        unsigned* bar = b.bar;
        __builtin_amdgcn_s_waitcnt(0);
        unsigned nloc = b.st[0], nx = b.st[1];
        if (nloc == 0u) { xcd_barrier_complete(bar, b.x, nloc, nx); b.st[0] = nloc; b.st[1] = nx; }
        const unsigned old = xb_add(&bar[XB_XSUB(b.x)], 1u);
        const unsigned gen = old / nloc;
        if (old + 1u == (gen + 1u) * nloc) {
            __builtin_amdgcn_fence(__ATOMIC_RELEASE, "agent");
            asm volatile("s_waitcnt vmcnt(0)" ::: "memory");
            const unsigned og = xb_add(&bar[XB_TOP], 1u);
            const unsigned tg = og / nx;
            if (og + 1u == (tg + 1u) * nx) xb_add(&bar[XB_TOPGEN], 1u);
            else XB_SPIN(xb_ld(&bar[XB_TOPGEN]) == tg, bar);
            __builtin_amdgcn_fence(__ATOMIC_ACQUIRE, "agent");
            xb_add(&bar[XB_XGEN(b.x)], 1u);
            asm volatile("s_waitcnt vmcnt(0)" ::: "memory");
        } else {
            XB_SPIN(xb_ld(&bar[XB_XGEN(b.x)]) == gen, bar);
            __builtin_amdgcn_fence(__ATOMIC_ACQUIRE, "agent");
            asm volatile("s_waitcnt vmcnt(0)" ::: "memory");
        }
    }
    __syncthreads();
}


#define QUEUE_LOOP(ctr, NITEMS, BODY) do { \
    volatile LAS unsigned* _mb = (volatile LAS unsigned*)(shm + 131072 + 8); \
    int it = bid; \
    while (it < (NITEMS)) { \
        unsigned _nx = 0u; if (threadIdx.x == 0) _nx = xb_add((ctr), 1u) + (unsigned)G; \
        BODY; \
        __syncthreads(); \
        if (threadIdx.x == 0) _mb[0] = _nx; \
        __syncthreads(); \
        it = (int)_mb[0]; \
    } } while (0)

__global__ __launch_bounds__(512) void mega(Params p) {
    extern __shared__ __attribute__((aligned(16))) unsigned char shm[];
    cg::grid_group grid = cg::this_grid();
    const int G = (int)gridDim.x, bid = (int)blockIdx.x;
    if (threadIdx.x < 4) ((volatile LAS unsigned*)(shm + 131072))[threadIdx.x] = 0u;
    __syncthreads();
    unsigned* qctr = (unsigned*)(p.ws + OFF_BAR) + 3584;
    const XcdBarrier xb = xcd_barrier_post((unsigned*)(p.ws + OFF_BAR), (volatile LAS unsigned*)(shm + 131072));
    for (int rep = 0; rep < 1 + DUP_P0; ++rep) phase0(p, shm, G);
    grid.sync();
#pragma unroll 1
    for (int l = 0; l < 4; ++l) {
        for (int rep = 0; rep < 1 + DUP_NORM; ++rep) norm_phase(p, l, G);
        xcd_barrier(xb);
        {
            pg8::Gemm g{WS_U(p), WS_WTIN(p) + (size_t)l * 7424 * 2048, NTOK, 7168, 2048};
            pg8::Order S; S.init(72, 28, G, bid, 0);
            EpiG1 E{WS_P(p)};
            for (int rep = 0; rep < 1 + DUP_G1; ++rep) pg8::gemm_phase<EpiG1, pg8::Order>((PG8_LAS unsigned char*)shm, g, S, E);
            {
                const int tq = tidx(), wave = tq >> 6, lane = tq & 63, fr = lane & 15, fq = lane >> 4;
                for (int wu = bid * 8 + wave; wu < NTOK / 16; wu += G * 8) {
                    const bf16_t* ap = WS_U(p) + (size_t)(wu * 16 + fr) * 2048 + 8 * fq;
                    const bf16_t* bp = WS_WTIN(p) + ((size_t)l * 7424 + 7168 + fr) * 2048 + 8 * fq;
                    f32x4 acc = (f32x4){0.f, 0.f, 0.f, 0.f};
#pragma unroll 8
                    for (int kk = 0; kk < 64; ++kk) { const bf16x8 a = *(const bf16x8*)(ap + kk * 32), bq = *(const bf16x8*)(bp + kk * 32); acc = __builtin_amdgcn_mfma_f32_16x16x32_bf16(a, bq, acc, 0, 0, 0); }
#pragma unroll
                    for (int r = 0; r < 4; ++r) WS_DTP(p)[(size_t)(wu * 16 + fq * 4 + r) * 16 + fr] = acc[r];
                }
            }
        }
        for (int rep = 0; rep < 1 + DUP_SYNC; ++rep) xcd_barrier(xb);
        for (int rep = 0; rep < 1 + DUP_E1; ++rep) {
            for (int it = bid; it < 144; it += G) prep_dt_item(p, l, it);
            for (int it = bid; it < 3456; it += G) prep_tile_item(p, l, it, shm);
            prep_elem(p, l, G);
        }
        { const int tq = tidx(), wave = tq >> 6, lane = tq & 63; for (int row = bid * 8 + wave; row < NTOK; row += G * 8) qkprep_row(p, l, row, lane); }
        xcd_barrier(xb);
        QUEUE_LOOP(qctr + (l * 3 + 0) * 64, 128 + 288, { if (it < 128) lru_sweep_item<0>(p, l, it, shm); else ssd_states_item(p, l, it - 128, shm); });
#if DUP_SWEEP
        __syncthreads(); for (int it = bid; it < 128; it += G) lru_sweep_item<0>(p, l, it, shm);
#endif
#if DUP_STATES
        __syncthreads(); for (int it = bid; it < 256; it += G) ssd_states_item(p, l, it, shm);
#endif
        xcd_barrier(xb);
        QUEUE_LOOP(qctr + (l * 3 + 1) * 64, 256 + 1152, { if (it < 256) ssd_recur_item(p, it); else attn_item<0>(p, l, it - 256, shm); });
#if DUP_ATTQ
        __syncthreads(); QUEUE_LOOP(qctr + (12 + l * 3 + 1) * 64, 1152, { attn_item<AMODE>(p, l, it, shm); });
#endif
        xcd_barrier(xb);
        QUEUE_LOOP(qctr + (l * 3 + 2) * 64, 128 + 288, { if (it < 128) lru_sweep_item<1>(p, l, it, shm); else ssd_final_item<0>(p, l, it - 128, shm); });
#if DUP_FINAL
        __syncthreads(); for (int it = bid; it < 256; it += G) ssd_final_item<FMODE>(p, l, it, shm);
#endif
        xcd_barrier(xb);
#ifndef SK_X4
        ssd_norm_phase(p, l, G);
#endif
        xcd_barrier(xb);
        {
            pg8::Gemm g{WS_MIX(p), WS_WTOUT(p) + (size_t)l * 2048 * 3072, NTOK, 2048, 3072};
            pg8::Order S; S.init(l == 3 ? 64 : 72, 8, G, bid, l == 3 ? 1 : 0);
            EpiG2 E{p, l};
#ifndef SK_G2
            pg8::gemm_phase<EpiG2, pg8::Order>((PG8_LAS unsigned char*)shm, g, S, E);
#endif
        }
        if (l < 3) xcd_barrier(xb);
    }
}

extern "C" void kernel_launch(void* const* d_in, const int* in_sizes, int n_in, void* d_out, int out_size, void* d_ws, size_t ws_size, hipStream_t stream) {
    static int grid = 0;
    if (grid == 0) {
        if (n_in != 25 || ws_size < WS_END) { fprintf(stderr, "kernel_launch: need 25 inputs and %zu bytes of workspace (got %d, %zu)\n", (size_t)WS_END, n_in, ws_size); grid = -1; return; }
        int dev = 0, cus = 0, per_cu = 0;
        hipGetDevice(&dev);
        hipDeviceGetAttribute(&cus, hipDeviceAttributeMultiprocessorCount, dev);
        if (hipFuncSetAttribute((const void*)mega, hipFuncAttributeMaxDynamicSharedMemorySize, LDS_BYTES) != hipSuccess) { fprintf(stderr, "kernel_launch: hipFuncSetAttribute failed\n"); grid = -1; return; }
        if (hipOccupancyMaxActiveBlocksPerMultiprocessor(&per_cu, (const void*)mega, 512, LDS_BYTES) != hipSuccess || per_cu < 1) { fprintf(stderr, "kernel_launch: occupancy query gave %d\n", per_cu); per_cu = 1; }
        (void)hipGetLastError();
        grid = cus * 1;
        if (grid <= 0) grid = 256;
    }
    if (grid < 0) return;
    Params p{};
    const float** pf = (const float**)&p;
    for (int i = 0; i < 25; ++i) pf[i] = (const float*)d_in[i];
    p.out = (float*)d_out; p.ws = (unsigned char*)d_ws;
    if (hipMemsetAsync((char*)d_ws + OFF_BAR, 0, 32768, stream) != hipSuccess) { fprintf(stderr, "kernel_launch: memset of barrier words failed\n"); return; }
    void* args[] = {&p};
    hipError_t e = hipLaunchCooperativeKernel((const void*)mega, dim3(grid), dim3(512), args, LDS_BYTES, stream);
    if (e != hipSuccess) fprintf(stderr, "cooperative launch failed: %s (grid %d)\n", hipGetErrorString(e), grid);
}
```

Before: 6.187 ms.

## Process two query heads per attention item and software-pipeline prep tile loads

Attention work items now cover two query heads sharing one KV head. Each K/V tile staged in LDS is reused for both heads, which halves the item count and the K/V staging traffic. Key columns are processed in two halves, and the row max/sum reductions use DPP row operations instead of shuffles. The prep-tile loop now prefetches the next item's global loads into registers while the current tile is finished. LDS grows to hold the larger per-wave P buffer, which raises register pressure and may lower occupancy.

```diff
diff --git a/kernel.hip b/kernel.hip
--- a/kernel.hip
+++ b/kernel.hip
@@ -13,6 +13,7 @@
 #define DUP_NORM 0
 #define DUP_SYNC 0
 #define DUP_E1 0
+#define E1SEL 0
 #define DUP_SWEEP 0
 #define DUP_STATES 0
 #define DUP_FINAL 0
@@ -171,7 +172,8 @@
                  OFF_XB = OFF_MIX + SZ_MIX, OFF_ST = OFF_XB + SZ_XB, OFF_AL = OFF_ST + SZ_ST, OFF_SUMA = OFF_AL + SZ_AL, OFF_SUMB = OFF_SUMA + SZ_SUM, OFF_BAR = OFF_SUMB + SZ_SUM, OFF_SBC = OFF_BAR + 32768, OFF_SBT = OFF_SBC + (size_t)NTOK * 512 * 2, OFF_DTA = OFF_SBT + (size_t)8 * 18 * 2 * 16384 * 2,
                  OFF_ACS = OFF_DTA + (size_t)NTOK * 32 * 4, OFF_HINL = OFF_ACS + (size_t)NTOK * 32 * 4, OFF_GW = OFF_HINL + SZ_SUM, OFF_DTP = OFF_GW + (size_t)4 * 16 * 16384 * 2, OFF_VT = OFF_DTP + (size_t)NTOK * 16 * 4, WS_END = OFF_VT + (size_t)8 * 18 * 2 * 16384 * 2;
 constexpr size_t OFF_LXC = OFF_U, OFF_SXT = OFF_U + (size_t)NTOK * 1024 * 2;
-constexpr int LDS_BYTES = 131072 + 16;
+constexpr int LDS_CTL = 147456;
+constexpr int LDS_BYTES = LDS_CTL + 16;
 
 struct Params {
     const float *x, *c, *ctx, *c_ctx, *norm_w, *ada_w, *ada_b, *w_in, *lru_conv_w, *lru_conv_b, *lru_ga_w, *lru_ga_b, *lru_gx_w, *lru_gx_b, *lru_lambda,
@@ -219,6 +221,16 @@
 }
 __device__ __forceinline__ u32x4 pack8(const f32x8 f) { u32x4 w; w.x = cvt_pk_bf16(f[0], f[1]); w.y = cvt_pk_bf16(f[2], f[3]); w.z = cvt_pk_bf16(f[4], f[5]); w.w = cvt_pk_bf16(f[6], f[7]); return w; }
 __device__ __forceinline__ void lds_barrier() { asm volatile("s_waitcnt lgkmcnt(0)" ::: "memory"); __builtin_amdgcn_s_barrier(); asm volatile("" ::: "memory"); }
+__device__ __forceinline__ float dpp_f(float v, int ctrl_sel) {
+    const int x = __builtin_bit_cast(int, v); int r;
+    if (ctrl_sel == 0) r = __builtin_amdgcn_update_dpp(x, x, 0xB1, 0xF, 0xF, false);
+    else if (ctrl_sel == 1) r = __builtin_amdgcn_update_dpp(x, x, 0x4E, 0xF, 0xF, false);
+    else if (ctrl_sel == 2) r = __builtin_amdgcn_update_dpp(x, x, 0x141, 0xF, 0xF, false);
+    else r = __builtin_amdgcn_update_dpp(x, x, 0x140, 0xF, 0xF, false);
+    return __builtin_bit_cast(float, r);
+}
+__device__ __forceinline__ float row16_max(float v) { v = fmaxf(v, dpp_f(v, 0)); v = fmaxf(v, dpp_f(v, 1)); v = fmaxf(v, dpp_f(v, 2)); v = fmaxf(v, dpp_f(v, 3)); return v; }
+__device__ __forceinline__ float row16_sum(float v) { v += dpp_f(v, 0); v += dpp_f(v, 1); v += dpp_f(v, 2); v += dpp_f(v, 3); return v; }
 __device__ __forceinline__ int chunk_at(int d, int pos) { return d == 0 ? pos : (pos < 2 ? 1 - pos : 19 - pos); }
 __device__ __forceinline__ int pos_of(int d, int c) { return d == 0 ? c : (c < 2 ? 1 - c : 19 - c); }
 __device__ __forceinline__ int rowmap32(int reg, int lane) { return (reg & 3) + 8 * (reg >> 2) + 4 * (lane >> 5); }
@@ -559,32 +571,38 @@
         }
     }
 }
-__device__ __forceinline__ void prep_tile_item(const Params& p, int l, int item, unsigned char* shm) {
-    const int tid = tidx();
-    const int t24 = item % 24, bc = item / 24, c = bc % NCH, b = bc / NCH, t0 = c * 128;
-    const bf16_t* Pb = WS_P(p) + (size_t)b * TPB * LDP;
+struct PrepTile { int col0, ch0, t0, lo, hi, conv; const bf16_t* Pb; bf16_t* dst; };
+__device__ __forceinline__ PrepTile prep_tile_decode(const Params& p, int item) {
+    PrepTile T;
+    const int t24 = item % 24, bc = item / 24, c = bc % NCH, b = bc / NCH;
+    T.t0 = c * 128; T.Pb = WS_P(p) + (size_t)b * TPB * LDP; T.ch0 = 0; T.conv = t24 < 20;
+    if (t24 < 16) { T.ch0 = t24 * 64; T.col0 = C_XBC + T.ch0; T.dst = WS_SXT(p) + ((size_t)((b * 18 + c) * 16 + t24)) * 8192; }
+    else if (t24 < 20) { const int q = t24 - 16, g = q >> 1, nh = q & 1; T.ch0 = 1024 + g * 128 + nh * 64; T.col0 = C_XBC + T.ch0; T.dst = WS_SBT(p) + ((size_t)((b * 18 + c) * 2 + g)) * 16384 + (size_t)nh * 64 * 128; }
+    else { const int q = t24 - 20, kh = q >> 1, dh = q & 1; T.col0 = C_V + kh * 128 + dh * 64; T.dst = WS_VT(p) + ((size_t)((b * 18 + c) * 2 + kh)) * 16384 + (size_t)dh * 64 * 128; }
+    T.lo = T.t0 < 256 ? 0 : 256; T.hi = T.t0 < 256 ? 256 : TPB;
+    return T;
+}
+__device__ __forceinline__ void prep_tile_load(const PrepTile& T, int tid, u32x4 (&raw)[2][4]) {
+#pragma unroll
+    for (int k = 0; k < 2; ++k) {
+        const int idx = tid + k * 512, cgi = idx & 7, t = T.t0 + (idx >> 3);
+#pragma unroll
+        for (int q = 0; q < 4; ++q) {
+            const int tt = T.conv ? t - 2 + q : t;
+            const bool ok = T.conv ? (tt >= T.lo && tt < T.hi) : (q == 2);
+            raw[k][q] = ok ? *(const u32x4*)(T.Pb + (size_t)tt * LDP + T.col0 + cgi * 8) : (u32x4){0u, 0u, 0u, 0u};
+        }
+    }
+}
+__device__ __forceinline__ void prep_tile_finish(const Params& p, int l, const PrepTile& T, int tid, const u32x4 (&raw)[2][4], unsigned char* shm) {
     bf16_t* sT = (bf16_t*)shm;
-    int col0, ch0 = 0; bf16_t* dst; const bool conv = t24 < 20;
-    if (t24 < 16) { ch0 = t24 * 64; col0 = C_XBC + ch0; dst = WS_SXT(p) + ((size_t)((b * 18 + c) * 16 + t24)) * 8192; }
-    else if (t24 < 20) { const int q = t24 - 16, g = q >> 1, nh = q & 1; ch0 = 1024 + g * 128 + nh * 64; col0 = C_XBC + ch0; dst = WS_SBT(p) + ((size_t)((b * 18 + c) * 2 + g)) * 16384 + (size_t)nh * 64 * 128; }
-    else { const int q = t24 - 20, kh = q >> 1, dh = q & 1; col0 = C_V + kh * 128 + dh * 64; dst = WS_VT(p) + ((size_t)((b * 18 + c) * 2 + kh)) * 16384 + (size_t)dh * 64 * 128; }
-    const int lo = t0 < 256 ? 0 : 256, hi = t0 < 256 ? 256 : TPB;
-    const float* cw = p.ssd_conv_w + l * 6144 + ch0; const float* cb = p.ssd_conv_b + l * 1536 + ch0;
-    u32x4 raw[2][4];
-#pragma unroll
-    for (int k = 0; k < 2; ++k) {
-        const int idx = tid + k * 512, cgi = idx & 7, t = t0 + (idx >> 3);
-        if (conv) {
-#pragma unroll
-            for (int q = 0; q < 4; ++q) { const int tt = t - 2 + q; raw[k][q] = (tt >= lo && tt < hi) ? *(const u32x4*)(Pb + (size_t)tt * LDP + col0 + cgi * 8) : (u32x4){0u, 0u, 0u, 0u}; }
-        } else raw[k][2] = *(const u32x4*)(Pb + (size_t)t * LDP + col0 + cgi * 8);
-    }
+    const float* cw = p.ssd_conv_w + l * 6144 + T.ch0; const float* cb = p.ssd_conv_b + l * 1536 + T.ch0;
     lds_barrier();
 #pragma unroll
     for (int k = 0; k < 2; ++k) {
         const int idx = tid + k * 512, cgi = idx & 7, tl = idx >> 3;
         f32x8 acc;
-        if (conv) {
+        if (T.conv) {
             const f32x4 b0 = *(const f32x4*)(cb + cgi * 8), b1 = *(const f32x4*)(cb + cgi * 8 + 4);
             acc[0] = b0.x; acc[1] = b0.y; acc[2] = b0.z; acc[3] = b0.w; acc[4] = b1.x; acc[5] = b1.y; acc[6] = b1.z; acc[7] = b1.w;
 #pragma unroll
@@ -606,7 +624,25 @@
         const int idx = tid + k * 512, r = idx >> 4, ck = idx & 15;
         const unsigned* sp = (const unsigned*)(sT + r * 130 + ck * 8);
         u32x4 o; o.x = sp[0]; o.y = sp[1]; o.z = sp[2]; o.w = sp[3];
-        *(u32x4*)(dst + r * 128 + ck * 8) = o;
+        *(u32x4*)(T.dst + r * 128 + ck * 8) = o;
+    }
+}
+__device__ __forceinline__ void prep_tiles(const Params& p, int l, int bid, int G, unsigned char* shm) {
+    const int tid = tidx();
+    if (bid >= 3456) return;
+    u32x4 raw[2][4], nraw[2][4];
+    { const PrepTile T0 = prep_tile_decode(p, bid); prep_tile_load(T0, tid, raw); }
+#pragma unroll 1
+    for (int it = bid; it < 3456; it += G) {
+        const bool more = it + G < 3456;
+        if (more) { const PrepTile Tn = prep_tile_decode(p, it + G); prep_tile_load(Tn, tid, nraw); }
+        { const PrepTile T = prep_tile_decode(p, it); prep_tile_finish(p, l, T, tid, raw, shm); }
+        if (more) {
+#pragma unroll
+            for (int k = 0; k < 2; ++k)
+#pragma unroll
+                for (int q = 0; q < 4; ++q) raw[k][q] = nraw[k][q];
+        }
     }
 }
 __device__ __forceinline__ void prep_dt_item(const Params& p, int l, int item) {
@@ -858,19 +894,24 @@
 template <int MODE>
 __device__ __forceinline__ void attn_item(const Params& p, int l, int item, unsigned char* shm) {
     const int tid = tidx(), lane = tid & 63, wave = tid >> 6, fr = lane & 15, fq = lane >> 4;
-    const int hq = item & 7, bq = item >> 3, qblk = bq % NCH, b = bq / NCH, kh = hq >> 2;
+    const int hp = item & 3, bq = item >> 2, qblk = bq % NCH, b = bq / NCH, kh = hp >> 1;
     const bf16_t* P = WS_P(p);
-    bf16_t* sK = (bf16_t*)shm; bf16_t* sVT = (bf16_t*)(shm + 34816); bf16_t* sPw = (bf16_t*)(shm + 69632) + wave * (16 * 136);
+    bf16_t* sK = (bf16_t*)shm; bf16_t* sVT = (bf16_t*)(shm + 34816); bf16_t* sPw = (bf16_t*)(shm + 69632) + wave * (2 * 16 * 136);
     const size_t tokq0 = (size_t)b * TPB + qblk * 128;
-    bf16x8 aq[4];
-#pragma unroll
-    for (int kk = 0; kk < 4; ++kk) aq[kk] = *(const bf16x8*)(P + (tokq0 + wave * 16 + fr) * LDP + C_Q + hq * 128 + kk * 32 + 8 * fq);
-    float m[4], ls[4]; f32x4 O[8];
-    const float sink = p.att_sink[l * 8 + hq];
-#pragma unroll
-    for (int r = 0; r < 4; ++r) { m[r] = sink; ls[r] = 1.f; }
-#pragma unroll
-    for (int nd = 0; nd < 8; ++nd) O[nd] = (f32x4){0.f, 0.f, 0.f, 0.f};
+    bf16x8 aq[2][4];
+#pragma unroll
+    for (int hd = 0; hd < 2; ++hd)
+#pragma unroll
+        for (int kk = 0; kk < 4; ++kk) aq[hd][kk] = *(const bf16x8*)(P + (tokq0 + wave * 16 + fr) * LDP + C_Q + (hp * 2 + hd) * 128 + kk * 32 + 8 * fq);
+    float m[2][4], ls[2][4]; f32x4 O[2][8];
+#pragma unroll
+    for (int hd = 0; hd < 2; ++hd) {
+        const float sink = p.att_sink[l * 8 + hp * 2 + hd];
+#pragma unroll
+        for (int r = 0; r < 4; ++r) { m[hd][r] = sink; ls[hd][r] = 1.f; }
+#pragma unroll
+        for (int nd = 0; nd < 8; ++nd) O[hd][nd] = (f32x4){0.f, 0.f, 0.f, 0.f};
+    }
     const int nlat = qblk - 2;
     const int kb_lo = nlat - 1 < 0 ? 0 : nlat - 1, kb_hi = nlat + 1 > 15 ? 15 : nlat + 1;
     const int ntl = qblk < 2 ? 2 : 2 + (kb_hi - kb_lo + 1);
@@ -881,6 +922,7 @@
 #pragma unroll
         for (int k = 0; k < 4; ++k) { const int idx = tid + k * 512; kr[k] = *(const u32x4*)(kbase + (size_t)(idx >> 4) * LDP + (idx & 15) * 8); vr[k] = *(const u32x4*)(vtb + idx * 8); }
     }
+#pragma unroll 1
     for (int ti = 0; ti < ntl; ++ti) {
         const bool masked = ti >= 2; const int kb = kb_lo + (ti - 2);
         lds_barrier();
@@ -898,72 +940,90 @@
             for (int k = 0; k < 4; ++k) { const int idx = tid + k * 512; kr[k] = *(const u32x4*)(kbase + (size_t)(idx >> 4) * LDP + (idx & 15) * 8); vr[k] = *(const u32x4*)(vtn + idx * 8); }
         }
         lds_barrier();
-        f32x4 s[8];
-#pragma unroll
-        for (int nt = 0; nt < 8; ++nt) {
-            s[nt] = (f32x4){0.f, 0.f, 0.f, 0.f};
-#pragma unroll
-            for (int kk = 0; kk < 4; ++kk) if (MODE < 4) { const bf16x8 bk = *(const bf16x8*)(sK + (nt * 16 + fr) * 136 + kk * 32 + 8 * fq); s[nt] = __builtin_amdgcn_mfma_f32_16x16x32_bf16(aq[kk], bk, s[nt], 0, 0, 0); }
-        }
-        if (masked) {
-#pragma unroll
-            for (int nt = 0; nt < 8; ++nt)
-#pragma unroll
-                for (int r = 0; r < 4; ++r) { const int rel = (nlat * 128 + wave * 16 + fq * 4 + r) - (kb * 128 + nt * 16 + fr); if (rel > 128 || rel < -128) s[nt][r] = -INFINITY; }
-        }
-        float alpha[4] = {1.f, 1.f, 1.f, 1.f};
-        if (MODE < 3) {
+#pragma unroll 1
+        for (int hf = 0; hf < 2; ++hf) {
+            f32x4 s[2][4];
+#pragma unroll
+            for (int nt = 0; nt < 4; ++nt) {
+                s[0][nt] = (f32x4){0.f, 0.f, 0.f, 0.f}; s[1][nt] = (f32x4){0.f, 0.f, 0.f, 0.f};
+#pragma unroll
+                for (int kk = 0; kk < 4; ++kk) {
+                    const bf16x8 bk = *(const bf16x8*)(sK + ((hf * 4 + nt) * 16 + fr) * 136 + kk * 32 + 8 * fq);
+                    s[0][nt] = __builtin_amdgcn_mfma_f32_16x16x32_bf16(aq[0][kk], bk, s[0][nt], 0, 0, 0);
+                    s[1][nt] = __builtin_amdgcn_mfma_f32_16x16x32_bf16(aq[1][kk], bk, s[1][nt], 0, 0, 0);
+                }
+                __builtin_amdgcn_sched_barrier(0);
+            }
+            if (masked) {
+#pragma unroll
+                for (int nt = 0; nt < 4; ++nt)
+#pragma unroll
+                    for (int r = 0; r < 4; ++r) { const int rel = (nlat * 128 + wave * 16 + fq * 4 + r) - (kb * 128 + (hf * 4 + nt) * 16 + fr); if (rel > 128 || rel < -128) { s[0][nt][r] = -INFINITY; s[1][nt][r] = -INFINITY; } }
+            }
+#pragma unroll
+            for (int hd = 0; hd < 2; ++hd) {
+                float alpha[4];
+#pragma unroll
+                for (int r = 0; r < 4; ++r) {
+                    float mx = fmaxf(fmaxf(s[hd][0][r], s[hd][1][r]), fmaxf(s[hd][2][r], s[hd][3][r]));
+                    mx = row16_max(mx);
+                    const float mn = fmaxf(m[hd][r], mx);
+                    alpha[r] = __expf(m[hd][r] - mn); m[hd][r] = mn;
+                    float rs = 0.f;
+#pragma unroll
+                    for (int nt = 0; nt < 4; ++nt) { const float pv = __expf(s[hd][nt][r] - mn); s[hd][nt][r] = pv; rs += pv; }
+                    rs = row16_sum(rs);
+                    ls[hd][r] = ls[hd][r] * alpha[r] + rs;
+                }
+#pragma unroll
+                for (int nd = 0; nd < 8; ++nd) { O[hd][nd].x *= alpha[0]; O[hd][nd].y *= alpha[1]; O[hd][nd].z *= alpha[2]; O[hd][nd].w *= alpha[3]; }
+#pragma unroll
+                for (int nt = 0; nt < 4; ++nt)
+#pragma unroll
+                    for (int r = 0; r < 4; ++r) sPw[hd * (16 * 136) + (fq * 4 + r) * 136 + nt * 16 + fr] = f2bf(s[hd][nt][r]);
+            }
+            asm volatile("s_waitcnt lgkmcnt(0)" ::: "memory");
+#pragma unroll
+            for (int kk = 0; kk < 2; ++kk) {
+                const bf16x8 ap0 = *(const bf16x8*)(sPw + fr * 136 + kk * 32 + 8 * fq);
+                const bf16x8 ap1 = *(const bf16x8*)(sPw + 16 * 136 + fr * 136 + kk * 32 + 8 * fq);
+#pragma unroll
+                for (int nd = 0; nd < 8; ++nd) {
+                    const bf16x8 bv = *(const bf16x8*)(sVT + (nd * 16 + fr) * 136 + hf * 64 + kk * 32 + 8 * fq);
+                    O[0][nd] = __builtin_amdgcn_mfma_f32_16x16x32_bf16(ap0, bv, O[0][nd], 0, 0, 0);
+                    O[1][nd] = __builtin_amdgcn_mfma_f32_16x16x32_bf16(ap1, bv, O[1][nd], 0, 0, 0);
+                    if (nd == 3) __builtin_amdgcn_sched_barrier(0);
+                }
+                __builtin_amdgcn_sched_barrier(0);
+            }
+            asm volatile("s_waitcnt lgkmcnt(0)" ::: "memory");
+        }
+    }
+#pragma unroll
+    for (int hd = 0; hd < 2; ++hd) {
+        const int hq = hp * 2 + hd;
+        u32x4 agr[4];
+#pragma unroll
+        for (int k = 0; k < 4; ++k) { const int idx = tid + k * 512; agr[k] = *(const u32x4*)(P + (tokq0 + (idx >> 4)) * LDP + C_AG + hq * 128 + (idx & 15) * 8); }
+        lds_barrier();
 #pragma unroll
         for (int r = 0; r < 4; ++r) {
-            float mx = s[0][r];
-#pragma unroll
-            for (int nt = 1; nt < 8; ++nt) mx = fmaxf(mx, s[nt][r]);
-            mx = fmaxf(mx, __shfl_xor(mx, 1)); mx = fmaxf(mx, __shfl_xor(mx, 2)); mx = fmaxf(mx, __shfl_xor(mx, 4)); mx = fmaxf(mx, __shfl_xor(mx, 8));
-            const float mn = fmaxf(m[r], mx);
-            alpha[r] = __expf(m[r] - mn); m[r] = mn;
-            float rs = 0.f;
-#pragma unroll
-            for (int nt = 0; nt < 8; ++nt) { const float pv = __expf(s[nt][r] - mn); s[nt][r] = pv; rs += pv; }
-            rs += __shfl_xor(rs, 1); rs += __shfl_xor(rs, 2); rs += __shfl_xor(rs, 4); rs += __shfl_xor(rs, 8);
-            ls[r] = ls[r] * alpha[r] + rs;
-        }
-        }
-#pragma unroll
-        for (int nd = 0; nd < 8; ++nd) { O[nd].x *= alpha[0]; O[nd].y *= alpha[1]; O[nd].z *= alpha[2]; O[nd].w *= alpha[3]; }
-#pragma unroll
-        for (int nt = 0; nt < 8; ++nt)
-#pragma unroll
-            for (int r = 0; r < 4; ++r) if (MODE < 2) sPw[(fq * 4 + r) * 136 + nt * 16 + fr] = f2bf(s[nt][r]);
-        asm volatile("s_waitcnt lgkmcnt(0)" ::: "memory");
-#pragma unroll
-        for (int kk = 0; kk < 4; ++kk) if (MODE < 2) {
-            const bf16x8 ap = *(const bf16x8*)(sPw + fr * 136 + kk * 32 + 8 * fq);
-#pragma unroll
-            for (int nd = 0; nd < 8; ++nd) { const bf16x8 bv = *(const bf16x8*)(sVT + (nd * 16 + fr) * 136 + kk * 32 + 8 * fq); O[nd] = __builtin_amdgcn_mfma_f32_16x16x32_bf16(ap, bv, O[nd], 0, 0, 0); }
-        }
-    }
-    u32x4 agr[4];
-#pragma unroll
-    for (int k = 0; k < 4; ++k) { const int idx = tid + k * 512; agr[k] = *(const u32x4*)(P + (tokq0 + (idx >> 4)) * LDP + C_AG + hq * 128 + (idx & 15) * 8); }
-    lds_barrier();
-#pragma unroll
-    for (int r = 0; r < 4; ++r) {
-        const float il = __builtin_amdgcn_rcpf(ls[r]);
-#pragma unroll
-        for (int nd = 0; nd < 8; ++nd) sK[(wave * 16 + fq * 4 + r) * 136 + nd * 16 + fr] = f2bf(O[nd][r] * il);
-    }
-    lds_barrier();
-#pragma unroll
-    for (int k = 0; k < 4; ++k) {
-        const int idx = tid + k * 512, rr = idx >> 4, ck = idx & 15;
-        const f32x8 ov = unpack8(*(const u32x4*)(sK + rr * 136 + ck * 8)), gv = unpack8(agr[k]);
-        f32x8 o;
-#pragma unroll
-        for (int e = 0; e < 8; ++e) o[e] = ov[e] * siluf(gv[e]);
-        if (MODE < 1) *(u32x4*)(WS_MIX(p) + (tokq0 + rr) * MIXW + 1024 + hq * 128 + ck * 8) = pack8(o); else asm volatile("" :: "v"(o[0]), "v"(o[7]));
-    }
-}
-
+            const float il = __builtin_amdgcn_rcpf(ls[hd][r]);
+#pragma unroll
+            for (int nd = 0; nd < 8; ++nd) sK[(wave * 16 + fq * 4 + r) * 136 + nd * 16 + fr] = f2bf(O[hd][nd][r] * il);
+        }
+        lds_barrier();
+#pragma unroll
+        for (int k = 0; k < 4; ++k) {
+            const int idx = tid + k * 512, rr = idx >> 4, ck = idx & 15;
+            const f32x8 ov = unpack8(*(const u32x4*)(sK + rr * 136 + ck * 8)), gv = unpack8(agr[k]);
+            f32x8 o;
+#pragma unroll
+            for (int e = 0; e < 8; ++e) o[e] = ov[e] * siluf(gv[e]);
+            *(u32x4*)(WS_MIX(p) + (tokq0 + rr) * MIXW + 1024 + hq * 128 + ck * 8) = pack8(o);
+        }
+    }
+}
 
 #define XB_TMO      128
 #define XB_XCNT(j)  (256  + 64 * (j))
@@ -982,7 +1042,7 @@
 struct XcdBarrier { unsigned* bar; unsigned x; volatile LAS unsigned* st; };
 __device__ __forceinline__ XcdBarrier xcd_barrier_post(unsigned* bar, volatile LAS unsigned* st) {
     XcdBarrier b; b.bar = bar; b.x = xb_xcc_id(); b.st = st;
-    if (threadIdx.x == 0) (void)xb_add(&bar[XB_XCNT(b.x)], 1u);
+    if (tidx() == 0) (void)xb_add(&bar[XB_XCNT(b.x)], 1u);
     return b;
 }
 __device__ __forceinline__ void xcd_barrier_complete(unsigned* bar, unsigned x, unsigned& nloc, unsigned& nx) {
@@ -1001,7 +1061,7 @@
 __device__ __forceinline__ void xcd_barrier(const XcdBarrier& b) {
     asm volatile("s_waitcnt vmcnt(0)" ::: "memory");
     __syncthreads();
-    if (threadIdx.x == 0) {
+    if (tidx() == 0) {
         unsigned* bar = b.bar;
         __builtin_amdgcn_s_waitcnt(0);
         unsigned nloc = b.st[0], nx = b.st[1];
@@ -1029,13 +1089,13 @@
 
 
 #define QUEUE_LOOP(ctr, NITEMS, BODY) do { \
-    volatile LAS unsigned* _mb = (volatile LAS unsigned*)(shm + 131072 + 8); \
+    volatile LAS unsigned* _mb = (volatile LAS unsigned*)(shm + LDS_CTL + 8); \
     int it = bid; \
     while (it < (NITEMS)) { \
-        unsigned _nx = 0u; if (threadIdx.x == 0) _nx = xb_add((ctr), 1u) + (unsigned)G; \
+        unsigned _nx = 0u; if (tidx() == 0) _nx = xb_add((ctr), 1u) + (unsigned)G; \
         BODY; \
         __syncthreads(); \
-        if (threadIdx.x == 0) _mb[0] = _nx; \
+        if (tidx() == 0) _mb[0] = _nx; \
         __syncthreads(); \
         it = (int)_mb[0]; \
     } } while (0)
@@ -1044,10 +1104,10 @@
     extern __shared__ __attribute__((aligned(16))) unsigned char shm[];
     cg::grid_group grid = cg::this_grid();
     const int G = (int)gridDim.x, bid = (int)blockIdx.x;
-    if (threadIdx.x < 4) ((volatile LAS unsigned*)(shm + 131072))[threadIdx.x] = 0u;
+    if (tidx() < 4) ((volatile LAS unsigned*)(shm + LDS_CTL))[tidx()] = 0u;
     __syncthreads();
     unsigned* qctr = (unsigned*)(p.ws + OFF_BAR) + 3584;
-    const XcdBarrier xb = xcd_barrier_post((unsigned*)(p.ws + OFF_BAR), (volatile LAS unsigned*)(shm + 131072));
+    const XcdBarrier xb = xcd_barrier_post((unsigned*)(p.ws + OFF_BAR), (volatile LAS unsigned*)(shm + LDS_CTL));
     for (int rep = 0; rep < 1 + DUP_P0; ++rep) phase0(p, shm, G);
     grid.sync();
 #pragma unroll 1
@@ -1074,9 +1134,9 @@
         }
         for (int rep = 0; rep < 1 + DUP_SYNC; ++rep) xcd_barrier(xb);
         for (int rep = 0; rep < 1 + DUP_E1; ++rep) {
-            for (int it = bid; it < 144; it += G) prep_dt_item(p, l, it);
-            for (int it = bid; it < 3456; it += G) prep_tile_item(p, l, it, shm);
-            prep_elem(p, l, G);
+            if (rep == 0 || E1SEL == 0 || E1SEL == 1) for (int it = bid; it < 144; it += G) prep_dt_item(p, l, it);
+            if (rep == 0 || E1SEL == 0 || E1SEL == 2) { __syncthreads(); prep_tiles(p, l, bid, G, shm); }
+            if (rep == 0 || E1SEL == 0 || E1SEL == 3) prep_elem(p, l, G);
         }
         { const int tq = tidx(), wave = tq >> 6, lane = tq & 63; for (int row = bid * 8 + wave; row < NTOK; row += G * 8) qkprep_row(p, l, row, lane); }
         xcd_barrier(xb);
@@ -1088,9 +1148,9 @@
         __syncthreads(); for (int it = bid; it < 256; it += G) ssd_states_item(p, l, it, shm);
 #endif
         xcd_barrier(xb);
-        QUEUE_LOOP(qctr + (l * 3 + 1) * 64, 256 + 1152, { if (it < 256) ssd_recur_item(p, it); else attn_item<0>(p, l, it - 256, shm); });
+        QUEUE_LOOP(qctr + (l * 3 + 1) * 64, 256 + 576, { if (it < 256) ssd_recur_item(p, it); else attn_item<0>(p, l, it - 256, shm); });
 #if DUP_ATTQ
-        __syncthreads(); QUEUE_LOOP(qctr + (12 + l * 3 + 1) * 64, 1152, { attn_item<AMODE>(p, l, it, shm); });
+        __syncthreads(); QUEUE_LOOP(qctr + (12 + l * 3 + 1) * 64, 576, { attn_item<AMODE>(p, l, it, shm); });
 #endif
         xcd_barrier(xb);
         QUEUE_LOOP(qctr + (l * 3 + 2) * 64, 128 + 288, { if (it < 128) lru_sweep_item<1>(p, l, it, shm); else ssd_final_item<0>(p, l, it - 128, shm); });
```

After: 6.096 ms. About the same (-1.5%).
